# Kernel tuning notes

Measured on AMD Instinct MI355X. Metric: run time of the kernel, lower is better.

## Reference

```python
"""Two layers of a hybrid decoder trunk with parallel gated token mixers.

Each layer has two sandwich-normed, adaLN-modulated sub-layers:
  1. hybrid mixer: one combined input projection feeds three causal mixers
     (HGRN2 gated linear recurrence, dilated sliding-window attention with a
     shared T5 relative bias, Conformer convolution module). Each branch is
     projected to D_MODEL, merged with per-channel sigmoid gates, then one
     output projection.
  2. squared-ReLU MLP.
Inputs: x (BATCH, SEQ, D_MODEL), c (BATCH, D_MODEL), per-layer weights stacked
on a leading DEPTH axis, a shared relative-bias table (32, 12).
Output: (BATCH, SEQ, D_MODEL).
"""
import math
import jax, jax.numpy as jnp
from jax import lax
import numpy as np

D_MODEL = 2048
BATCH = 4
SEQ = 2048
DEPTH = 2

A_HEADS = 8
A_EXPAND = 128
A_HEAD_V = 128
A_WIDTH = A_HEADS * A_EXPAND
A_CHUNK = 16
B_GROUPS = ((128, 1), (512, 4), (2048, 16))
B_HEADS_PER_GROUP = 4
B_HEADS = B_HEADS_PER_GROUP * len(B_GROUPS)
B_HEAD_DIM = 64
B_WIDTH = B_HEADS * B_HEAD_DIM
B_OUT = B_HEADS_PER_GROUP * B_HEAD_DIM
C_WIDTH = 768
C_KERNEL = 31
REL_BUCKETS = 32
REL_MAX_DIST = 2048
D_FF = 4 * D_MODEL
N_BRANCH = 3
IN_SPLITS = (A_WIDTH, A_WIDTH, A_HEADS * A_HEAD_V, A_HEADS * A_HEAD_V,
             B_WIDTH, B_WIDTH, B_WIDTH, C_WIDTH, C_WIDTH)
IN_WIDTH = sum(IN_SPLITS)
EPS = 1e-6
MASK_VALUE = -1e30
TINY = 1e-30


def rms_norm(x, w):
    xf = x.astype(jnp.float32)
    y = xf * lax.rsqrt(jnp.mean(xf * xf, axis=-1, keepdims=True) + EPS)
    return (y * w).astype(x.dtype)


def layer_norm(x, g, b):
    xf = x.astype(jnp.float32)
    mu = jnp.mean(xf, axis=-1, keepdims=True)
    var = jnp.mean(jnp.square(xf - mu), axis=-1, keepdims=True)
    return ((xf - mu) * lax.rsqrt(var + EPS) * g + b).astype(x.dtype)


def split_cols(a, sizes):
    idx = [int(v) for v in np.cumsum(sizes)[:-1]]
    return jnp.split(a, idx, axis=-1)


def hgrn2_mixer(q_pre, f_pre, inp, og, lb, norm_w):
    """HGRN2: S_t = diag(f_t) S_{t-1} + (1-f_t) outer i_t ; o_t = S_t^T q_t, chunkwise.
    q_pre, f_pre: (B,S,H*K); inp, og: (B,S,H*V); lb: (H*K,); returns (B,S,H*V)."""
    f32 = jnp.float32
    Bsz, S, _ = q_pre.shape
    H, K, V, C = A_HEADS, A_EXPAND, A_HEAD_V, A_CHUNK
    N = S // C

    def chunks(a, d):
        return a.astype(f32).reshape(Bsz, N, C, H, d).transpose(0, 3, 1, 2, 4)

    lb = jnp.maximum(lb.astype(f32), 0.0).reshape(H, K)[None, :, None, None, :]
    z = chunks(f_pre, K)
    log_f = jnp.logaddexp(jnp.log(lb + TINY), jnp.log1p(-lb) + jax.nn.log_sigmoid(z))
    k = (1.0 - lb) * jax.nn.sigmoid(-z)
    q = jax.nn.silu(chunks(q_pre, K))
    v = chunks(inp, V)
    b = jnp.cumsum(log_f, axis=3)
    causal = jnp.tril(jnp.ones((C, C), bool))
    decay = jnp.exp(jnp.where(causal[:, :, None],
                              b[..., :, None, :] - b[..., None, :, :], MASK_VALUE))
    attn = jnp.einsum('bhntk,bhntsk,bhnsk->bhnts', q, decay, k)
    o = jnp.einsum('bhnts,bhnsv->bhntv', attn, v)
    b_last = b[..., -1, :]
    delta = jnp.einsum('bhnck,bhncv->bhnkv', k * jnp.exp(b_last[..., None, :] - b), v)

    def step(state, xs):
        dec, dlt = xs
        return dec[..., None] * state + dlt, state

    _, s_prev = lax.scan(step, jnp.zeros((Bsz, H, K, V), f32),
                         (jnp.moveaxis(jnp.exp(b_last), 2, 0), jnp.moveaxis(delta, 2, 0)))
    s_prev = jnp.moveaxis(s_prev, 0, 2)
    o = o + jnp.einsum('bhnck,bhnkv->bhncv', q * jnp.exp(b), s_prev)
    o = o.transpose(0, 2, 3, 1, 4).reshape(Bsz, S, H, V)
    o = rms_norm(o, norm_w) * jax.nn.silu(og.astype(f32).reshape(Bsz, S, H, V))
    return o.reshape(Bsz, S, H * V).astype(q_pre.dtype)


def t5_bucket(dist):
    """Causal T5 bucket of a non-negative distance."""
    exact = REL_BUCKETS // 2
    d = jnp.maximum(dist, 1).astype(jnp.float32)
    large = exact + (jnp.log(d / exact) / math.log(REL_MAX_DIST / exact)
                     * (REL_BUCKETS - exact)).astype(jnp.int32)
    return jnp.where(dist < exact, dist, jnp.clip(large, exact, REL_BUCKETS - 1))


def dilated_window_group(q, k, v, bias_tab, window, dil):
    """Query t attends keys t - j*dil, j = 0..window/dil. q,k,v: (B,S,H,Dh).
    Keys are gathered by stride into residue subsequences, then banded blocks.
    Returns output (B,S,H,Dh) and log softmax denominator (B,S,H)."""
    f32 = jnp.float32
    Bsz, S, H, Dh = q.shape
    J = window // dil
    Q = J
    L = S // dil
    nb = -(-L // Q)
    Lp = nb * Q

    def strided(a):
        a = a.reshape(Bsz, L, dil, H, Dh).transpose(0, 2, 1, 3, 4)
        return jnp.pad(a, ((0, 0), (0, 0), (0, Lp - L), (0, 0), (0, 0)))

    def band(a):
        a = jnp.pad(a, ((0, 0), (0, 0), (Q, 0), (0, 0), (0, 0))).reshape(Bsz, dil, nb + 1, Q, H, Dh)
        return jnp.concatenate([a[:, :, :-1], a[:, :, 1:]], axis=3)

    qb = strided(q).reshape(Bsz, dil, nb, Q, H, Dh)
    kb, vb = band(strided(k)), band(strided(v))
    steps = jnp.arange(Q)[:, None] + Q - jnp.arange(2 * Q)[None, :]
    key_pos = jnp.arange(nb)[:, None] * Q + jnp.arange(2 * Q)[None, :] - Q
    valid = ((steps >= 0) & (steps <= J))[None] & (key_pos >= 0)[:, None, :]
    bias = bias_tab[t5_bucket(jnp.clip(steps, 0, J) * dil)].transpose(2, 0, 1)
    logits = (jnp.einsum('brnqhd,brnkhd->brnhqk', qb, kb).astype(f32) * (Dh ** -0.5)
              + bias.astype(f32))
    logits = jnp.where(valid[None, None, :, None], logits, MASK_VALUE)
    m = jnp.max(logits, axis=-1, keepdims=True)
    p = jnp.exp(logits - m)
    z = jnp.sum(p, axis=-1, keepdims=True)
    o = jnp.einsum('brnhqk,brnkhd->brnqhd', p / z, vb.astype(f32))
    lse = (m + jnp.log(z))[..., 0]
    o = o.reshape(Bsz, dil, Lp, H, Dh)[:, :, :L].transpose(0, 2, 1, 3, 4).reshape(Bsz, S, H, Dh)
    lse = (lse.transpose(0, 1, 2, 4, 3).reshape(Bsz, dil, Lp, H)[:, :, :L]
           .transpose(0, 2, 1, 3).reshape(Bsz, S, H))
    return o, lse


def dilated_attention_mixer(q, k, v, rel_bias):
    """q,k,v: (B,S,B_WIDTH); group outputs combined per head slot by softmax denominators."""
    Bsz, S, _ = q.shape
    shp = (Bsz, S, B_HEADS, B_HEAD_DIM)
    q, k, v = q.reshape(shp), k.reshape(shp), v.reshape(shp)
    outs, lses = [], []
    for g, (window, dil) in enumerate(B_GROUPS):
        hs = slice(g * B_HEADS_PER_GROUP, (g + 1) * B_HEADS_PER_GROUP)
        o, lse = dilated_window_group(q[:, :, hs], k[:, :, hs], v[:, :, hs],
                                      rel_bias[:, hs], window, dil)
        outs.append(o)
        lses.append(lse)
    alpha = jax.nn.softmax(jnp.stack(lses, axis=0), axis=0)
    out = jnp.sum(alpha[..., None] * jnp.stack(outs, axis=0), axis=0)
    return out.reshape(Bsz, S, B_OUT).astype(q.dtype)


def conv_module(a, gate, conv_w, conv_b, ln_g, ln_b):
    """Conformer conv module body: GLU -> causal depthwise conv -> LayerNorm -> swish."""
    u = a * jax.nn.sigmoid(gate)
    y = lax.conv_general_dilated(u, conv_w[:, None, :], window_strides=(1,),
                                 padding=((C_KERNEL - 1, 0),),
                                 dimension_numbers=('NWC', 'WIO', 'NWC'),
                                 feature_group_count=C_WIDTH) + conv_b
    return jax.nn.silu(layer_norm(y, ln_g, ln_b))


def setup_inputs(seed: int = 0) -> dict:
    key = jax.random.key(seed)
    ks = jax.random.split(key, 26)
    f32 = jnp.float32

    def nrm(k, shape, scale):
        return jax.random.normal(k, shape, f32) * scale

    D = D_MODEL
    return {
        "x": nrm(ks[0], (BATCH, SEQ, D), 1.0),
        "c": nrm(ks[1], (BATCH, D), 1.0),
        "rel_bias": nrm(ks[2], (REL_BUCKETS, B_HEADS), 0.5),
        "hgrn_lb_logits": nrm(ks[3], (DEPTH, A_WIDTH), 1.0),
        "w_ada": nrm(ks[4], (DEPTH, D, 6 * D), 0.3 * D ** -0.5),
        "b_ada": nrm(ks[5], (DEPTH, 6 * D), 0.02),
        "mix_norm_pre": 1.0 + nrm(ks[6], (DEPTH, D), 0.05),
        "mix_norm_post": 1.0 + nrm(ks[7], (DEPTH, D), 0.05),
        "w_in": nrm(ks[8], (DEPTH, D, IN_WIDTH), D ** -0.5),
        "w_gate": nrm(ks[9], (DEPTH, D, N_BRANCH * D), D ** -0.5),
        "b_gate": nrm(ks[10], (DEPTH, N_BRANCH * D), 0.02),
        "hgrn_norm_w": 1.0 + nrm(ks[11], (DEPTH, A_HEAD_V), 0.05),
        "conv_w": nrm(ks[12], (DEPTH, C_KERNEL, C_WIDTH), C_KERNEL ** -0.5),
        "conv_b": nrm(ks[13], (DEPTH, C_WIDTH), 0.02),
        "conv_ln_g": 1.0 + nrm(ks[14], (DEPTH, C_WIDTH), 0.05),
        "conv_ln_b": nrm(ks[15], (DEPTH, C_WIDTH), 0.02),
        "w_a_out": nrm(ks[16], (DEPTH, A_HEADS * A_HEAD_V, D), (A_HEADS * A_HEAD_V) ** -0.5),
        "w_b_out": nrm(ks[17], (DEPTH, B_OUT, D), B_OUT ** -0.5),
        "w_c_out": nrm(ks[18], (DEPTH, C_WIDTH, D), C_WIDTH ** -0.5),
        "w_o": nrm(ks[19], (DEPTH, D, D), D ** -0.5),
        "mlp_norm_pre": 1.0 + nrm(ks[20], (DEPTH, D), 0.05),
        "mlp_norm_post": 1.0 + nrm(ks[21], (DEPTH, D), 0.05),
        "w_up": nrm(ks[22], (DEPTH, D, D_FF), D ** -0.5),
        "w_down": nrm(ks[23], (DEPTH, D_FF, D), D_FF ** -0.5),
    }


def reference(x, c, rel_bias, hgrn_lb_logits, w_ada, b_ada, mix_norm_pre, mix_norm_post,
              w_in, w_gate, b_gate, hgrn_norm_w, conv_w, conv_b, conv_ln_g, conv_ln_b,
              w_a_out, w_b_out, w_c_out, w_o, mlp_norm_pre, mlp_norm_post, w_up, w_down):
    Bsz, S, D = x.shape
    sm = jax.nn.softmax(hgrn_lb_logits.astype(jnp.float32), axis=0)
    lower_bounds = jnp.cumsum(sm, axis=0) - sm[0]
    c_act = jax.nn.silu(c)
    for l in range(DEPTH):
        mod = c_act @ w_ada[l] + b_ada[l]
        sh1, sc1, g1, sh2, sc2, g2 = jnp.split(mod[:, None, :], 6, axis=-1)

        h = rms_norm(x, mix_norm_pre[l]) * (1.0 + sc1) + sh1
        a_q, a_f, a_i, a_g, b_q, b_k, b_v, c_a, c_g = split_cols(h @ w_in[l], IN_SPLITS)
        ya = hgrn2_mixer(a_q, a_f, a_i, a_g, lower_bounds[l], hgrn_norm_w[l])
        yb = dilated_attention_mixer(b_q, b_k, b_v, rel_bias)
        yc = conv_module(c_a, c_g, conv_w[l], conv_b[l], conv_ln_g[l], conv_ln_b[l])
        gates = jax.nn.sigmoid(h @ w_gate[l] + b_gate[l]).reshape(Bsz, S, N_BRANCH, D)
        merged = (gates[:, :, 0] * (ya @ w_a_out[l])
                  + gates[:, :, 1] * (yb @ w_b_out[l])
                  + gates[:, :, 2] * (yc @ w_c_out[l]))
        x = x + g1 * rms_norm(merged @ w_o[l], mix_norm_post[l])

        h = rms_norm(x, mlp_norm_pre[l]) * (1.0 + sc2) + sh2
        y = jnp.square(jax.nn.relu(h @ w_up[l])) @ w_down[l]
        x = x + g2 * rms_norm(y, mlp_norm_post[l])
    return x
```

## Files before the change

kernel.hip:

```cpp
#include <hip/hip_runtime.h>
#include <cstdio>
#include <cstdint>

#ifndef PROBE_PHASE
#define PROBE_PHASE -1
#endif
#ifndef MK_ONE_LAUNCH
#define MK_ONE_LAUNCH 1
#endif

namespace pg8 {
#define PG8_LAS __attribute__((address_space(3)))
typedef unsigned short bf16_t;
typedef short bf16x8 __attribute__((ext_vector_type(8)));
typedef float f32x4 __attribute__((ext_vector_type(4)));
typedef unsigned u32x4 __attribute__((ext_vector_type(4)));
constexpr int BM = 256, BK = 64, HALF = 128, HTB = HALF * BK * 2, STAGE_BYTES = 8 * HTB, NXCD = 8, WGM = 4;

__host__ __device__ __forceinline__ int lds_byte(int r, int c) { const int st = (r >> 4) * 2 + (c >> 5), rr = r & 15, cc = c & 31, ob = rr * 64 + cc * 2; return st * 1024 + (ob ^ (((ob >> 9) & 1) << 5)); }
__host__ __device__ __forceinline__ void stage_rc(int b, int& R, int& C) { const int st = b / 1024, sb = b % 1024, swz = sb ^ (((sb >> 9) & 1) << 5); R = (st >> 1) * 16 + swz / 64; C = (st & 1) * 32 + (swz % 64) / 2; }
__host__ __device__ __forceinline__ int perm32(int rho) { const int n = rho >> 4, i = rho & 15; return 8 * (i >> 2) + 4 * n + (i & 3); }

struct Unit { int pm, pn, koff, nt, seg; };
struct Gemm { const bf16_t* A; const bf16_t* Bt; int lda, ldb; };

__device__ __forceinline__ void tile_of(int L, int nM, int nN, int& pm, int& pn) {
    const int nwg = nM * nN; int wgid = L;
    { const int q = nwg / NXCD, r = nwg % NXCD, xcd = wgid % NXCD, off = wgid / NXCD; wgid = (xcd < r ? xcd * (q + 1) : r * (q + 1) + (xcd - r) * q) + off; }
    const int nig = WGM * nN, gid = wgid / nig, fm = gid * WGM, gsz = (nM - fm) < WGM ? (nM - fm) : WGM;
    pm = fm + ((wgid % nig) % gsz); pn = (wgid % nig) / gsz;
}
struct StaticOrder {
    int nM, nN, nwg, G, c, nt;
    __device__ void init(int M, int N, int K, int G_, int c_) { nM = M / BM; nN = N / BM; nwg = nM * nN; G = G_; c = c_; nt = K / BK; }
    __device__ bool next(int i, Unit& u) const {
        const long L = (long)i * G + c; if (L >= nwg) return false;
        tile_of((int)L, nM, nN, u.pm, u.pn); u.koff = 0; u.nt = nt; u.seg = 0; return true;
    }
};
struct SegOrder3 {
    int nM, nN, nwg, G, c;
    __device__ void init(int M, int N, int G_, int c_) { nM = M / BM; nN = N / BM; nwg = nM * nN; G = G_; c = c_; }
    __device__ bool next(int i, Unit& u) const {
        const int ti = i / 3, seg = i - ti * 3; const long L = (long)ti * G + c; if (L >= nwg) return false;
        tile_of((int)L, nM, nN, u.pm, u.pn); u.seg = seg;
        u.koff = seg == 0 ? 0 : (seg == 1 ? 1024 : 1280); u.nt = seg == 0 ? 16 : (seg == 1 ? 4 : 12); return true;
    }
};

typedef __bf16 bf16x2_t __attribute__((ext_vector_type(2)));
__device__ __forceinline__ unsigned cvt_pk_bf16(float lo, float hi) { bf16x2_t v; v[0] = (__bf16)lo; v[1] = (__bf16)hi; return __builtin_bit_cast(unsigned, v); }
__device__ __forceinline__ float bf_lo(unsigned w) { return __uint_as_float(w << 16); }
__device__ __forceinline__ float bf_hi(unsigned w) { return __uint_as_float(w & 0xffff0000u); }
__device__ __forceinline__ float sigmoidf_fast(float x) { return __builtin_amdgcn_rcpf(1.0f + __expf(-x)); }

struct EpiF32 {
    static constexpr bool PERM = false, KEEP_ACC = false;
    float* C; int ldc;
    __device__ __forceinline__ void operator()(const f32x4 (&acc)[2][2][4][2], const Unit& u, int wr, int wc, int fr, int fq) const {
        const int row0 = u.pm * BM + wr * 64 + fr, col0 = u.pn * BM + wc * 32 + 4 * fq;
#pragma unroll
        for (int ai = 0; ai < 2; ++ai)
#pragma unroll
            for (int m = 0; m < 4; ++m) { float* rowp = C + (size_t)(row0 + ai * HALF + m * 16) * ldc + col0;
#pragma unroll
                for (int bj = 0; bj < 2; ++bj)
#pragma unroll
                    for (int n = 0; n < 2; ++n) *(f32x4*)(rowp + bj * HALF + n * 16) = acc[ai][bj][m][n]; }
    }
};
struct EpiBf16 {
    static constexpr bool PERM = true, KEEP_ACC = false;
    bf16_t* O; int ldc;
    __device__ __forceinline__ void operator()(const f32x4 (&acc)[2][2][4][2], const Unit& u, int wr, int wc, int fr, int fq) const {
        const int row0 = u.pm * BM + wr * 64 + fr, col0 = u.pn * BM + wc * 32 + 8 * fq;
#pragma unroll
        for (int ai = 0; ai < 2; ++ai)
#pragma unroll
            for (int m = 0; m < 4; ++m) { bf16_t* rowp = O + (size_t)(row0 + ai * HALF + m * 16) * ldc + col0;
#pragma unroll
                for (int bj = 0; bj < 2; ++bj) { const f32x4 v0 = acc[ai][bj][m][0], v1 = acc[ai][bj][m][1];
                    u32x4 w; w.x = cvt_pk_bf16(v0[0], v0[1]); w.y = cvt_pk_bf16(v0[2], v0[3]); w.z = cvt_pk_bf16(v1[0], v1[1]); w.w = cvt_pk_bf16(v1[2], v1[3]);
                    *(u32x4*)(rowp + bj * HALF) = w; } }
    }
};
struct EpiInGate {
    static constexpr bool PERM = true, KEEP_ACC = false;
    bf16_t* INP; bf16_t* GATES; const float* bgate;
    __device__ __forceinline__ void operator()(const f32x4 (&acc)[2][2][4][2], const Unit& u, int wr, int wc, int fr, int fq) const {
        const int row0 = u.pm * BM + wr * 64 + fr; const bool gate = u.pn >= 31;
        const int colt = (gate ? (u.pn - 31) : u.pn) * BM, ldc = gate ? 6144 : 7936; bf16_t* base = gate ? GATES : INP;
        const int col0 = colt + wc * 32 + 8 * fq;
        f32x4 bv[2][2];
#pragma unroll
        for (int bj = 0; bj < 2; ++bj)
#pragma unroll
            for (int n = 0; n < 2; ++n) bv[bj][n] = gate ? *(const f32x4*)(bgate + col0 + bj * HALF + 4 * n) : (f32x4){0.f, 0.f, 0.f, 0.f};
        if (u.pn >= 25 && u.pn < 31) {
            bf16_t* ub = INP + (size_t)row0 * 7936 + 6400 + (u.pn - 25) * 128 + wc * 32 + 8 * fq;
#pragma unroll
            for (int ai = 0; ai < 2; ++ai)
#pragma unroll
                for (int m = 0; m < 4; ++m) { f32x4 v0 = acc[ai][0][m][0], v1 = acc[ai][0][m][1]; const f32x4 g0 = acc[ai][1][m][0], g1 = acc[ai][1][m][1];
#pragma unroll
                    for (int j = 0; j < 4; ++j) { v0[j] *= sigmoidf_fast(g0[j]); v1[j] *= sigmoidf_fast(g1[j]); }
                    u32x4 w; w.x = cvt_pk_bf16(v0[0], v0[1]); w.y = cvt_pk_bf16(v0[2], v0[3]); w.z = cvt_pk_bf16(v1[0], v1[1]); w.w = cvt_pk_bf16(v1[2], v1[3]);
                    *(u32x4*)(ub + (size_t)(ai * HALF + m * 16) * 7936) = w; }
            return;
        }
        const int hact = (u.pn < 4 || (u.pn >= 12 && u.pn < 16)) ? 1 : ((u.pn >= 4 && u.pn < 8) ? 2 : 0);
#pragma unroll
        for (int ai = 0; ai < 2; ++ai)
#pragma unroll
            for (int m = 0; m < 4; ++m) { bf16_t* rowp = base + (size_t)(row0 + ai * HALF + m * 16) * ldc + col0;
#pragma unroll
                for (int bj = 0; bj < 2; ++bj) { f32x4 v0 = acc[ai][bj][m][0] + bv[bj][0], v1 = acc[ai][bj][m][1] + bv[bj][1];
                    if (hact == 1) {
#pragma unroll
                        for (int j = 0; j < 4; ++j) { v0[j] *= sigmoidf_fast(v0[j]); v1[j] *= sigmoidf_fast(v1[j]); } }
                    if (hact == 2) {
#pragma unroll
                        for (int j = 0; j < 4; ++j) { v0[j] = sigmoidf_fast(-v0[j]); v1[j] = sigmoidf_fast(-v1[j]); } }
                    if (gate) {
#pragma unroll
                        for (int j = 0; j < 4; ++j) { v0[j] = fmaxf(sigmoidf_fast(v0[j]), 1e-20f); v1[j] = fmaxf(sigmoidf_fast(v1[j]), 1e-20f); } }
                    u32x4 w; w.x = cvt_pk_bf16(v0[0], v0[1]); w.y = cvt_pk_bf16(v0[2], v0[3]); w.z = cvt_pk_bf16(v1[0], v1[1]); w.w = cvt_pk_bf16(v1[2], v1[3]);
                    *(u32x4*)(rowp + bj * HALF) = w; } }
    }
};
struct EpiRelu2 {
    static constexpr bool PERM = true, KEEP_ACC = false;
    bf16_t* O; int ldc;
    __device__ __forceinline__ void operator()(const f32x4 (&acc)[2][2][4][2], const Unit& u, int wr, int wc, int fr, int fq) const {
        const int row0 = u.pm * BM + wr * 64 + fr, col0 = u.pn * BM + wc * 32 + 8 * fq;
#pragma unroll
        for (int ai = 0; ai < 2; ++ai)
#pragma unroll
            for (int m = 0; m < 4; ++m) { bf16_t* rowp = O + (size_t)(row0 + ai * HALF + m * 16) * ldc + col0;
#pragma unroll
                for (int bj = 0; bj < 2; ++bj) { f32x4 v0 = acc[ai][bj][m][0], v1 = acc[ai][bj][m][1];
#pragma unroll
                    for (int j = 0; j < 4; ++j) { const float a = fmaxf(v0[j], 0.f), b = fmaxf(v1[j], 0.f); v0[j] = a * a; v1[j] = b * b; }
                    u32x4 w; w.x = cvt_pk_bf16(v0[0], v0[1]); w.y = cvt_pk_bf16(v0[2], v0[3]); w.z = cvt_pk_bf16(v1[0], v1[1]); w.w = cvt_pk_bf16(v1[2], v1[3]);
                    *(u32x4*)(rowp + bj * HALF) = w; } }
    }
};
struct EpiMerge {
    static constexpr bool PERM = true, KEEP_ACC = true;
    bf16_t* MERGED; const bf16_t* GATES;
    __device__ __forceinline__ void operator()(f32x4 (&acc)[2][2][4][2], const Unit& u, int wr, int wc, int fr, int fq) const {
        const int row0 = u.pm * BM + wr * 64 + fr, col0 = u.pn * BM + wc * 32 + 8 * fq; const int seg = u.seg;
#pragma unroll
        for (int ai = 0; ai < 2; ++ai)
#pragma unroll
            for (int m = 0; m < 4; ++m) { const size_t row = (size_t)(row0 + ai * HALF + m * 16);
#pragma unroll
                for (int bj = 0; bj < 2; ++bj) {
                    const bf16_t* gp = GATES + row * 6144 + col0 + bj * HALF;
                    f32x4& a0 = acc[ai][bj][m][0]; f32x4& a1 = acc[ai][bj][m][1];
                    if (seg != 2) {
                        const u32x4 gn = *(const u32x4*)(gp + seg * 2048), gd = *(const u32x4*)(gp + (seg + 1) * 2048);
                        a0[0] *= bf_lo(gn.x) * __builtin_amdgcn_rcpf(bf_lo(gd.x)); a0[1] *= bf_hi(gn.x) * __builtin_amdgcn_rcpf(bf_hi(gd.x));
                        a0[2] *= bf_lo(gn.y) * __builtin_amdgcn_rcpf(bf_lo(gd.y)); a0[3] *= bf_hi(gn.y) * __builtin_amdgcn_rcpf(bf_hi(gd.y));
                        a1[0] *= bf_lo(gn.z) * __builtin_amdgcn_rcpf(bf_lo(gd.z)); a1[1] *= bf_hi(gn.z) * __builtin_amdgcn_rcpf(bf_hi(gd.z));
                        a1[2] *= bf_lo(gn.w) * __builtin_amdgcn_rcpf(bf_lo(gd.w)); a1[3] *= bf_hi(gn.w) * __builtin_amdgcn_rcpf(bf_hi(gd.w));
                    } else {
                        const u32x4 g = *(const u32x4*)(gp + 2 * 2048);
                        u32x4 w; w.x = cvt_pk_bf16(a0[0] * bf_lo(g.x), a0[1] * bf_hi(g.x)); w.y = cvt_pk_bf16(a0[2] * bf_lo(g.y), a0[3] * bf_hi(g.y));
                        w.z = cvt_pk_bf16(a1[0] * bf_lo(g.z), a1[1] * bf_hi(g.z)); w.w = cvt_pk_bf16(a1[2] * bf_lo(g.w), a1[3] * bf_hi(g.w));
                        *(u32x4*)(MERGED + row * 2048 + col0 + bj * HALF) = w; } } }
    }
};

template <class Epi, class Sched, bool ALIGN_EPI = true>
__device__ __forceinline__ void gemm_phase(PG8_LAS unsigned char* lds, const Gemm g, const Sched& S, const Epi& E) {
    const int tid = threadIdx.x, wid = __builtin_amdgcn_readfirstlane(tid >> 6), lane = tid & 63, wr = wid >> 2, wc = wid & 3, fr = lane & 15, fq = lane >> 4;
    unsigned voffA[2], voffB[2];
#pragma unroll
    for (int i = 0; i < 2; ++i) { int R, C; stage_rc(tid * 16 + i * 8192, R, C); const int Rb = Epi::PERM ? ((R & ~31) + perm32(R & 31)) : R;
        voffA[i] = (unsigned)(R * g.lda + C) * 2u; voffB[i] = (unsigned)(Rb * g.ldb + C) * 2u; }
    const size_t kstep = (size_t)(BK * 2);
    const size_t hstepA = (size_t)HALF * g.lda * 2, hstepB = (size_t)HALF * g.ldb * 2;
    const size_t tstepA = 2 * hstepA, tstepB = 2 * hstepB;
    const unsigned ldsw = (unsigned)wid * 1024u;
    const int aoff = lds_byte(wr * 64 + fr, fq * 8), boff = lds_byte(wc * 32 + fr, fq * 8);
#define PG8_SA(b, h) (((b) * 2 + (h)) * HTB)
#define PG8_SB(b, h) ((4 + (b) * 2 + (h)) * HTB)
#define PG8_STAGE(bufoff, gbase, voff) do { _Pragma("unroll") for (int _i = 0; _i < 2; ++_i) \
        __builtin_amdgcn_global_load_lds((const unsigned*)((const char*)(gbase) + (voff)[_i]), (PG8_LAS unsigned*)(lds + (bufoff) + ldsw + _i * 8192), 16, 0, 0); } while (0)
#define PG8_LDA(dst, b, h) do { _Pragma("unroll") for (int m = 0; m < 4; ++m) _Pragma("unroll") for (int k = 0; k < 2; ++k) dst[m][k] = *(const PG8_LAS bf16x8*)(lds + PG8_SA(b, h) + aoff + m * 2048 + k * 1024); } while (0)
#define PG8_LDB(dst, b, h) do { _Pragma("unroll") for (int n = 0; n < 2; ++n) _Pragma("unroll") for (int k = 0; k < 2; ++k) dst[n][k] = *(const PG8_LAS bf16x8*)(lds + PG8_SB(b, h) + boff + n * 2048 + k * 1024); } while (0)
#define PG8_MMA(ai, bj, At, Bt) do { __builtin_amdgcn_s_setprio(1); _Pragma("unroll") for (int m = 0; m < 4; ++m) _Pragma("unroll") for (int n = 0; n < 2; ++n) _Pragma("unroll") for (int k = 0; k < 2; ++k) \
        acc[ai][bj][m][n] = __builtin_amdgcn_mfma_f32_16x16x32_bf16(Bt[n][k], At[m][k], acc[ai][bj][m][n], 0, 0, 0); __builtin_amdgcn_s_setprio(0); } while (0)
#define PG8_WAIT_V(n) asm volatile("s_waitcnt vmcnt(" #n ")" ::: "memory")
#define PG8_WAIT_L(n) asm volatile("s_waitcnt lgkmcnt(" #n ")" ::: "memory")
#define PG8_BAR __builtin_amdgcn_s_barrier()
#define PG8_SCHED __builtin_amdgcn_sched_barrier(0)
    Unit cur, nxt; int ui = 0;
    if (!S.next(0, cur)) return;
    f32x4 acc[2][2][4][2];
#pragma unroll
    for (int a = 0; a < 2; ++a)
#pragma unroll
        for (int b = 0; b < 2; ++b)
#pragma unroll
            for (int m = 0; m < 4; ++m)
#pragma unroll
                for (int n = 0; n < 2; ++n) acc[a][b][m][n] = (f32x4){0.f, 0.f, 0.f, 0.f};
    bf16x8 At[4][2], B0[2][2], B1[2][2];
    const char* cA = (const char*)g.A + (size_t)cur.pm * tstepA + (size_t)cur.koff * 2; const char* cB = (const char*)g.Bt + (size_t)cur.pn * tstepB + (size_t)cur.koff * 2;
    PG8_STAGE(PG8_SB(0, 0), cB, voffB); PG8_STAGE(PG8_SB(0, 1), cB + hstepB, voffB); PG8_STAGE(PG8_SA(0, 0), cA, voffA); PG8_STAGE(PG8_SA(0, 1), cA + hstepA, voffA);
    if (wr == 1) PG8_BAR;
    PG8_WAIT_V(2); PG8_BAR;
    PG8_STAGE(PG8_SB(1, 0), cB + kstep, voffB); PG8_STAGE(PG8_SA(1, 0), cA + kstep, voffA); PG8_STAGE(PG8_SB(1, 1), cB + hstepB + kstep, voffB);
    PG8_WAIT_V(6); PG8_BAR;
    for (;;) {
        const bool has_next = S.next(ui + 1, nxt);
        const char* nA = has_next ? (const char*)g.A + (size_t)nxt.pm * tstepA + (size_t)nxt.koff * 2 : cA;
        const char* nB = has_next ? (const char*)g.Bt + (size_t)nxt.pn * tstepB + (size_t)nxt.koff * 2 : cB;
        const int nt = cur.nt;
        for (int t = 0; t < nt; t += 2) {
            const bool last = (t == nt - 2);
            const char* a1 = cA + (size_t)(t + 1) * kstep;
            const char* a2 = last ? nA : cA + (size_t)(t + 2) * kstep; const char* b2 = last ? nB : cB + (size_t)(t + 2) * kstep;
            const char* a3 = a2 + kstep; const char* b3 = b2 + kstep;
            PG8_LDB(B0, 0, 0); PG8_LDB(B1, 0, 1); PG8_SCHED; PG8_LDA(At, 0, 0); PG8_STAGE(PG8_SA(1, 1), a1 + hstepA, voffA);
            PG8_WAIT_V(8); PG8_WAIT_L(0); PG8_BAR; PG8_MMA(0, 0, At, B0); PG8_MMA(0, 1, At, B1); PG8_BAR; PG8_SCHED;
            PG8_LDA(At, 0, 1); PG8_STAGE(PG8_SB(0, 0), b2, voffB); PG8_STAGE(PG8_SB(0, 1), b2 + hstepB, voffB); PG8_STAGE(PG8_SA(0, 0), a2, voffA);
            PG8_WAIT_V(8); PG8_WAIT_L(0); PG8_BAR; PG8_MMA(1, 0, At, B0); PG8_MMA(1, 1, At, B1); PG8_BAR; PG8_SCHED;
            PG8_LDB(B0, 1, 0); PG8_LDB(B1, 1, 1); PG8_SCHED; PG8_LDA(At, 1, 0); PG8_STAGE(PG8_SA(0, 1), a2 + hstepA, voffA);
            PG8_WAIT_V(8); PG8_WAIT_L(0); PG8_BAR; PG8_MMA(0, 0, At, B0); PG8_MMA(0, 1, At, B1); PG8_BAR; PG8_SCHED;
            PG8_LDA(At, 1, 1); PG8_STAGE(PG8_SB(1, 0), b3, voffB); PG8_STAGE(PG8_SB(1, 1), b3 + hstepB, voffB); PG8_STAGE(PG8_SA(1, 0), a3, voffA);
            PG8_WAIT_V(8); PG8_WAIT_L(0); PG8_BAR; PG8_MMA(1, 0, At, B0); PG8_MMA(1, 1, At, B1); PG8_BAR; PG8_SCHED;
        }
        if constexpr (ALIGN_EPI) { if (wr == 0) PG8_BAR; }
        E(acc, cur, wr, wc, fr, fq);
        if (!has_next) break;
        if (!(Epi::KEEP_ACC && nxt.seg != 0)) {
#pragma unroll
        for (int a = 0; a < 2; ++a)
#pragma unroll
            for (int b = 0; b < 2; ++b)
#pragma unroll
                for (int m = 0; m < 4; ++m)
#pragma unroll
                    for (int n = 0; n < 2; ++n) acc[a][b][m][n] = (f32x4){0.f, 0.f, 0.f, 0.f};
        }
        cur = nxt; cA = nA; cB = nB; ++ui;
        if constexpr (ALIGN_EPI) { if (wr == 1) PG8_BAR; }
    }
    PG8_WAIT_V(0);
    if constexpr (!ALIGN_EPI) { if (wr == 0) PG8_BAR; }
    PG8_BAR;
#undef PG8_SA
#undef PG8_SB
#undef PG8_STAGE
#undef PG8_LDA
#undef PG8_LDB
#undef PG8_MMA
#undef PG8_WAIT_V
#undef PG8_WAIT_L
#undef PG8_BAR
#undef PG8_SCHED
}
}

constexpr int NWAVES = 8, NTHREADS = 512;
constexpr int DM = 2048, NB = 4, SEQ = 2048, M = NB * SEQ, DEPTH = 2, DFF = 8192;
constexpr int NIN = 7936, NGATE = 6144, N1 = NIN + NGATE;
constexpr int OFF_AQ = 0, OFF_AF = 1024, OFF_AI = 2048, OFF_AG = 3072, OFF_BQ = 4096, OFF_BK = 4864, OFF_BV = 5632, OFF_CA = 6400, OFF_CG = 7168;
constexpr int YC_A = 0, YC_B = 1024, YC_C = 1280;
constexpr float EPS = 1e-6f;

constexpr size_t MiB = 1u << 20;
constexpr size_t WS_CTL = 0, CTL_ZERO_BYTES = 1 * MiB;
constexpr size_t WS_MOD = 1 * MiB;
constexpr size_t WS_LB = WS_MOD + 512 * 1024;
constexpr size_t WS_BIAS = WS_LB + 16 * 1024;
constexpr size_t WS_W = 2 * MiB, W_LAYER = 135 * MiB;
constexpr size_t WO_CAT1 = 0, WO_CAT2 = 55 * MiB, WO_O = 63 * MiB, WO_UP = 71 * MiB, WO_DOWN = 103 * MiB;
constexpr size_t WS_H = 272 * MiB;
constexpr size_t WS_INP = 304 * MiB;
constexpr size_t WS_GATES = 428 * MiB;
constexpr size_t WS_U = WS_INP;
constexpr size_t WS_YCAT = 524 * MiB;
constexpr size_t WS_MPART = 556 * MiB;
constexpr size_t WS_Y = WS_MPART;
constexpr size_t WS_MERGED = 620 * MiB;
constexpr size_t WS_ATTO = 652 * MiB;
constexpr size_t WS_ATTL = 676 * MiB;
constexpr size_t WS_HDEC = 676 * MiB + 512 * 1024;
constexpr size_t WS_HSTATE = WS_MPART;
constexpr size_t WS_END = 677 * MiB;

constexpr int G1_GEMM_CUS = 220;
constexpr int LDS_BYTES = 147456;
constexpr int RING_OFF = 0, MISC_OFF = LDS_BYTES - 256;

#define GAS __attribute__((address_space(1)))
#define LAS __attribute__((address_space(3)))
typedef unsigned short bf16;
typedef unsigned v4u __attribute__((ext_vector_type(4)));
typedef unsigned v2u __attribute__((ext_vector_type(2)));
typedef float f32x4 __attribute__((ext_vector_type(4)));
typedef float f32x2 __attribute__((ext_vector_type(2)));
typedef GAS unsigned gu32;
#define RLX_AGENT __ATOMIC_RELAXED, __HIP_MEMORY_SCOPE_AGENT
#define LDS_WAIT() asm volatile("s_waitcnt lgkmcnt(0)" ::: "memory")
__device__ __forceinline__ unsigned f2bf(float f) { unsigned u = __builtin_bit_cast(unsigned, f); return (u + 0x7fffu + ((u >> 16) & 1u)) >> 16; }
typedef __bf16 bf16x2_t __attribute__((ext_vector_type(2)));
__device__ __forceinline__ unsigned pk2(float lo, float hi) { bf16x2_t v; v[0] = (__bf16)lo; v[1] = (__bf16)hi; return __builtin_bit_cast(unsigned, v); }
__device__ __forceinline__ float bf2f(bf16 b) { return __uint_as_float(((unsigned)b) << 16); }
__device__ __forceinline__ float bflo(unsigned w) { return __uint_as_float(w << 16); }
__device__ __forceinline__ float bfhi(unsigned w) { return __uint_as_float(w & 0xffff0000u); }
__device__ __forceinline__ float sigm(float x) { return __builtin_amdgcn_rcpf(1.0f + __expf(-x)); }

#define XB_TMO      128
#define XB_XCNT(j)  (256  + 64 * (j))
#define XB_XSUB(j)  (1280 + 64 * (j))
#define XB_XGEN(j)  (2304 + 64 * (j))
#define XB_TOP      3328
#define XB_TOPGEN   3392
#define XCD_BAR_WORDS 3456
#define XB_SPIN_CAP (1u << 22)
__device__ __forceinline__ unsigned xb_ld(unsigned* p)              { return __hip_atomic_load(p, __ATOMIC_RELAXED, __HIP_MEMORY_SCOPE_AGENT); }
__device__ __forceinline__ unsigned xb_add(unsigned* p, unsigned v) { return __hip_atomic_fetch_add(p, v, __ATOMIC_RELAXED, __HIP_MEMORY_SCOPE_AGENT); }
__device__ __forceinline__ unsigned xb_xcc_id() { return (unsigned)__builtin_amdgcn_s_getreg((3 << 11) | 20) & 0xFu; }
#define XB_SPIN(cond, bar) do { unsigned _sp = 0; while (cond) { __builtin_amdgcn_s_sleep(1); \
    if ((++_sp & 255u) == 0u) { if (xb_ld(&(bar)[XB_TMO])) break; if (_sp > XB_SPIN_CAP) { atomicAdd(&(bar)[XB_TMO], 1u); break; } } } } while (0)
struct XcdBarrier { unsigned* bar; unsigned x; volatile LAS unsigned* st; };
__device__ __forceinline__ XcdBarrier xcd_barrier_post(unsigned* bar, volatile LAS unsigned* st) {
    XcdBarrier b; b.bar = bar; b.x = xb_xcc_id(); b.st = st;
    if (threadIdx.x == 0) (void)xb_add(&bar[XB_XCNT(b.x)], 1u);
    return b;
}
__device__ __forceinline__ void xcd_barrier_complete(unsigned* bar, unsigned x, unsigned& nloc, unsigned& nx) {
    const unsigned G = gridDim.x * gridDim.y * gridDim.z;
    unsigned sum, cnt, mine, sp = 0u;
    for (;;) {
        sum = 0u; cnt = 0u; mine = 0u;
#pragma unroll
        for (unsigned j = 0; j < 16; ++j) { const unsigned c = xb_ld(&bar[XB_XCNT(j)]); sum += c; cnt += (c > 0u) ? 1u : 0u; mine = (j == x) ? c : mine; }
        if (sum == G) break;
        __builtin_amdgcn_s_sleep(1);
        if ((++sp & 255u) == 0u) { if (xb_ld(&bar[XB_TMO])) break; if (sp > XB_SPIN_CAP) { atomicAdd(&bar[XB_TMO], 1u); break; } }
    }
    nloc = mine > 0u ? mine : 1u; nx = cnt > 0u ? cnt : 1u;
}
__device__ __forceinline__ void xcd_barrier(const XcdBarrier& b) {
    asm volatile("s_waitcnt vmcnt(0)" ::: "memory");
    __syncthreads();
    if (threadIdx.x == 0) {
        unsigned* bar = b.bar;
        __builtin_amdgcn_s_waitcnt(0);
        unsigned nloc = b.st[0], nx = b.st[1];
        if (nloc == 0u) { xcd_barrier_complete(bar, b.x, nloc, nx); b.st[0] = nloc; b.st[1] = nx; }
        const unsigned old = xb_add(&bar[XB_XSUB(b.x)], 1u);
        const unsigned gen = old / nloc;
        if (old + 1u == (gen + 1u) * nloc) {
            __builtin_amdgcn_fence(__ATOMIC_RELEASE, "agent");
            asm volatile("s_waitcnt vmcnt(0)" ::: "memory");
            const unsigned og = xb_add(&bar[XB_TOP], 1u);
            const unsigned tg = og / nx;
            if (og + 1u == (tg + 1u) * nx) xb_add(&bar[XB_TOPGEN], 1u);
            else XB_SPIN(xb_ld(&bar[XB_TOPGEN]) == tg, bar);
            __builtin_amdgcn_fence(__ATOMIC_ACQUIRE, "agent");
            xb_add(&bar[XB_XGEN(b.x)], 1u);
            asm volatile("s_waitcnt vmcnt(0)" ::: "memory");
        } else {
            XB_SPIN(xb_ld(&bar[XB_XGEN(b.x)]) == gen, bar);
            __builtin_amdgcn_fence(__ATOMIC_ACQUIRE, "agent");
            asm volatile("s_waitcnt vmcnt(0)" ::: "memory");
        }
    }
    __syncthreads();
}

struct Args { const float* in[24]; float* out; unsigned char* ws; int ph_lo, ph_hi; };
enum { IN_X = 0, IN_C, IN_RELB, IN_LBL, IN_WADA, IN_BADA, IN_NPRE, IN_NPOST, IN_WIN, IN_WGATE, IN_BGATE, IN_HNW, IN_CW, IN_CB, IN_CLG, IN_CLB,
       IN_WA, IN_WB, IN_WC, IN_WO, IN_MPRE, IN_MPOST, IN_WUP, IN_WDOWN };

struct Frame {
    LAS unsigned char* lds;
    int tid, lane, wave, G, bid;
    const Args* a;
    unsigned char* ws;
};

__device__ __forceinline__ float dpp_add(float v, const int ctrl_sel) {
    int x;
    if (ctrl_sel == 0) x = __builtin_amdgcn_update_dpp(0, __float_as_int(v), 0xB1, 0xf, 0xf, false);
    else if (ctrl_sel == 1) x = __builtin_amdgcn_update_dpp(0, __float_as_int(v), 0x4E, 0xf, 0xf, false);
    else if (ctrl_sel == 2) x = __builtin_amdgcn_update_dpp(0, __float_as_int(v), 0x141, 0xf, 0xf, false);
    else x = __builtin_amdgcn_update_dpp(0, __float_as_int(v), 0x140, 0xf, 0xf, false);
    return v + __int_as_float(x);
}
__device__ __forceinline__ float wave_sum(float v) {
    v = dpp_add(v, 0); v = dpp_add(v, 1); v = dpp_add(v, 2); v = dpp_add(v, 3);
    const float s0 = __int_as_float(__builtin_amdgcn_readlane(__float_as_int(v), 0)), s1 = __int_as_float(__builtin_amdgcn_readlane(__float_as_int(v), 16));
    const float s2 = __int_as_float(__builtin_amdgcn_readlane(__float_as_int(v), 32)), s3 = __int_as_float(__builtin_amdgcn_readlane(__float_as_int(v), 48));
    return (s0 + s1) + (s2 + s3);
}

struct TrItem { const float* src; bf16* dst; int N, ldt; };
__device__ __forceinline__ void tr_load(const TrItem& t, f32x4 (&v)[16], int lane) {
    const float* src = t.src + (size_t)(16 * (lane >> 4)) * t.N + 4 * (lane & 15);
#pragma unroll
    for (int i = 0; i < 16; ++i) v[i] = __builtin_nontemporal_load((const GAS f32x4*)(src + (size_t)i * t.N));
}
__device__ __forceinline__ void tr_finish(const TrItem& t, const f32x4 (&v)[16], LAS unsigned char* scr, int lane) {
    const int q = lane >> 4, p = lane & 15;
#pragma unroll
    for (int c = 0; c < 4; ++c) {
        v4u lo, hi;
        lo.x = pk2(v[0][c], v[1][c]); lo.y = pk2(v[2][c], v[3][c]); lo.z = pk2(v[4][c], v[5][c]); lo.w = pk2(v[6][c], v[7][c]);
        hi.x = pk2(v[8][c], v[9][c]); hi.y = pk2(v[10][c], v[11][c]); hi.z = pk2(v[12][c], v[13][c]); hi.w = pk2(v[14][c], v[15][c]);
        LAS unsigned char* d = scr + (4 * p + c) * 144 + q * 32;
        *(LAS v4u*)d = lo; *(LAS v4u*)(d + 16) = hi; }
    LDS_WAIT(); asm volatile("" ::: "memory");
#pragma unroll
    for (int j = 0; j < 8; ++j) { const int n = (lane >> 3) + 8 * j, ch = lane & 7;
        const v4u o = *(const LAS v4u*)(scr + n * 144 + ch * 16);
        *(GAS v4u*)(t.dst + (size_t)n * t.ldt + 8 * ch) = o; }
    LDS_WAIT(); asm volatile("" ::: "memory");
}

constexpr int TR_IN = 32 * 124, TR_GATE = 32 * 96, TR_A = 16 * 32, TR_B = 4 * 32, TR_C = 12 * 32, TR_O = 32 * 32, TR_UP = 32 * 128, TR_DOWN = 128 * 32;
constexpr int TR_PER_LAYER = TR_IN + TR_GATE + TR_A + TR_B + TR_C + TR_O + TR_UP + TR_DOWN, TR_FIRST = TR_IN + TR_GATE;
constexpr int PREP_ITEMS = (G1_GEMM_CUS < 256) ? TR_FIRST : 2 * TR_PER_LAYER;
__device__ __forceinline__ TrItem tr_decode(Frame& F, int it) {
    const Args& A = *F.a;
    const int l = it / TR_PER_LAYER; int r = it % TR_PER_LAYER;
    unsigned char* wl = F.ws + WS_W + (size_t)l * W_LAYER;
    const float* W; int N, ldt, row_off = 0, col_off = 0; bf16* WT;
    if (r < TR_IN) { W = A.in[IN_WIN] + (size_t)l * 2048 * NIN; N = NIN; WT = (bf16*)(wl + WO_CAT1); ldt = 2048; }
    else if ((r -= TR_IN) < TR_GATE) { W = A.in[IN_WGATE] + (size_t)l * 2048 * NGATE; N = NGATE; WT = (bf16*)(wl + WO_CAT1); ldt = 2048; row_off = NIN; }
    else if ((r -= TR_GATE) < TR_A) { W = A.in[IN_WA] + (size_t)l * 1024 * 2048; N = 2048; WT = (bf16*)(wl + WO_CAT2); ldt = 2048; }
    else if ((r -= TR_A) < TR_B) { W = A.in[IN_WB] + (size_t)l * 256 * 2048; N = 2048; WT = (bf16*)(wl + WO_CAT2); ldt = 2048; col_off = 1024; }
    else if ((r -= TR_B) < TR_C) { W = A.in[IN_WC] + (size_t)l * 768 * 2048; N = 2048; WT = (bf16*)(wl + WO_CAT2); ldt = 2048; col_off = 1280; }
    else if ((r -= TR_C) < TR_O) { W = A.in[IN_WO] + (size_t)l * 2048 * 2048; N = 2048; WT = (bf16*)(wl + WO_O); ldt = 2048; }
    else if ((r -= TR_O) < TR_UP) { W = A.in[IN_WUP] + (size_t)l * 2048 * 8192; N = 8192; WT = (bf16*)(wl + WO_UP); ldt = 2048; }
    else { r -= TR_UP; W = A.in[IN_WDOWN] + (size_t)l * 8192 * 2048; N = 2048; WT = (bf16*)(wl + WO_DOWN); ldt = 8192; }
    const int nblk = N / 64, kb = r / nblk, nb = r % nblk;
    int drow = row_off + 64 * nb;
    if (N == NIN && 64 * nb >= OFF_CA) {
        const int isg = (64 * nb >= OFF_CG) ? 1 : 0, ch = 64 * nb - (isg ? OFF_CG : OFF_CA);
        drow = OFF_CA + 256 * (ch >> 7) + 128 * isg + (ch & 127); }
    TrItem t; t.src = W + (size_t)(64 * kb) * N + 64 * nb; t.dst = WT + (size_t)drow * ldt + col_off + 64 * kb; t.N = N; t.ldt = ldt; return t;
}
__device__ __forceinline__ void transposes(Frame& F, int gw, int ngw, int lo_item, int hi_item) {
    LAS unsigned char* scr = F.lds + F.wave * 16384;
    for (int it = lo_item + gw; it < hi_item; it += 2 * ngw) {
        const bool two = (it + ngw) < hi_item;
        const TrItem t0 = tr_decode(F, it), t1 = tr_decode(F, two ? it + ngw : it);
        f32x4 v0[16], v1[16];
        tr_load(t0, v0, F.lane); if (two) tr_load(t1, v1, F.lane);
        tr_finish(t0, v0, scr, F.lane); if (two) tr_finish(t1, v1, scr, F.lane);
    }
}

__device__ __forceinline__ void gemv_items(Frame& F, int first, int last, int cb, int ncb) {
    const Args& A = *F.a;
    float* MOD = (float*)(F.ws + WS_MOD);
    LAS float* cact = (LAS float*)(F.lds);
    LAS float* red = (LAS float*)(F.lds + 32768);
    __syncthreads();
    for (int e = F.tid; e < 4 * 2048; e += NTHREADS) { const float c = A.in[IN_C][e]; cact[e] = c * sigm(c); }
    __syncthreads();
    for (int it = first + cb; it < last; it += ncb) {
        const int l = it / 384, cg = it % 384, c4 = F.tid & 7, kk = F.tid >> 3;
        const float* W = A.in[IN_WADA] + (size_t)l * 2048 * 12288 + cg * 32 + c4 * 4;
        float acc[4][4];
#pragma unroll
        for (int b = 0; b < 4; ++b)
#pragma unroll
            for (int j = 0; j < 4; ++j) acc[b][j] = 0.f;
#pragma unroll 1
        for (int k0 = kk; k0 < 2048; k0 += 64 * 16) {
            f32x4 wv[16];
#pragma unroll
            for (int u = 0; u < 16; ++u) wv[u] = __builtin_nontemporal_load((const GAS f32x4*)(W + (size_t)(k0 + 64 * u) * 12288));
#pragma unroll
            for (int u = 0; u < 16; ++u) {
#pragma unroll
                for (int b = 0; b < 4; ++b) { const float cv = cact[b * 2048 + k0 + 64 * u];
#pragma unroll
                    for (int j = 0; j < 4; ++j) acc[b][j] += cv * wv[u][j]; } }
        }
#pragma unroll
        for (int b = 0; b < 4; ++b)
#pragma unroll
            for (int j = 0; j < 4; ++j) red[(kk * 8 + c4) * 16 + b * 4 + j] = acc[b][j];
        __syncthreads();
        if (F.tid < 128) { const int b = F.tid >> 5, col = F.tid & 31, cc4 = col >> 2, j = col & 3; float sacc = 0.f;
            for (int q = 0; q < 64; ++q) sacc += red[(q * 8 + cc4) * 16 + b * 4 + j];
            MOD[((size_t)l * 4 + b) * 12288 + cg * 32 + col] = sacc + A.in[IN_BADA][l * 12288 + cg * 32 + col]; }
        __syncthreads();
    }
}
#ifndef GEMV_FIRST_ITEMS
#define GEMV_FIRST_ITEMS 768
#endif
constexpr int GEMV_FIRST = GEMV_FIRST_ITEMS, GEMV_ALL = 768;
__device__ __forceinline__ void prep_phase(Frame& F) {
    const Args& A = *F.a;
    float* LB = (float*)(F.ws + WS_LB); float* BT = (float*)(F.ws + WS_BIAS);
    gemv_items(F, 0, (G1_GEMM_CUS < 256) ? GEMV_FIRST : GEMV_ALL, F.bid, F.G);
    if (F.bid == F.G - 1) {
        for (int k = F.tid; k < 1024; k += NTHREADS) {
            const float a0 = A.in[IN_LBL][k], a1 = A.in[IN_LBL][1024 + k], mx = fmaxf(a0, a1), e0 = expf(a0 - mx), e1 = expf(a1 - mx), s0 = e0 / (e0 + e1), s1 = e1 / (e0 + e1);
            LB[k] = fmaxf(s0 - s0, 0.f); LB[1024 + k] = fmaxf((s0 + s1) - s0, 0.f);
        }
        for (int e = F.tid; e < 3 * 4 * 129; e += NTHREADS) {
            const int g = e / (4 * 129), r = e % (4 * 129), sl = r / 129, j = r % 129; const int dil = g == 0 ? 1 : (g == 1 ? 4 : 16);
            const int dist = j * dil; int bucket;
            if (dist < 16) bucket = dist; else { const float dd = (float)dist; int large = 16 + (int)(logf(dd / 16.0f) / logf(128.0f) * 16.0f); bucket = large < 16 ? 16 : (large > 31 ? 31 : large); }
            BT[(g * 4 + sl) * 132 + j] = A.in[IN_RELB][bucket * 12 + g * 4 + sl];
        }
    }
    __syncthreads();
    transposes(F, F.bid * NWAVES + F.wave, F.G * NWAVES, 0, PREP_ITEMS);
}

__device__ __forceinline__ void norm_phase(Frame& F, const float* xin, float* xout, const bf16* y, const float* g  , const float* wpost,
                                           const float* wpre, const float* sc, const float* sh, bf16* H) {
    const int gw = F.bid * NWAVES + F.wave, NGW = F.G * NWAVES;
    for (int m0 = 2 * gw; m0 < M; m0 += 2 * NGW) {
        const int b = m0 / SEQ;
        f32x4 v[2][8]; v4u yw[2][4];
#pragma unroll
        for (int r = 0; r < 2; ++r) { const GAS f32x4* xr = (const GAS f32x4*)(xin + (size_t)(m0 + r) * DM) + 2 * F.lane;
#pragma unroll
            for (int j = 0; j < 4; ++j) { v[r][2 * j] = xr[128 * j]; v[r][2 * j + 1] = xr[128 * j + 1]; }
            if (y) { const GAS v4u* yr = (const GAS v4u*)(y + (size_t)(m0 + r) * DM) + F.lane;
#pragma unroll
                for (int j = 0; j < 4; ++j) yw[r][j] = yr[64 * j]; } }
#pragma unroll
        for (int r = 0; r < 2; ++r) {
            const int m = m0 + r;
            if (y) {
                f32x4 yv[8]; float ss = 0.f;
#pragma unroll
                for (int j = 0; j < 4; ++j) { const v4u w = yw[r][j]; yv[2 * j] = (f32x4){bflo(w.x), bfhi(w.x), bflo(w.y), bfhi(w.y)}; yv[2 * j + 1] = (f32x4){bflo(w.z), bfhi(w.z), bflo(w.w), bfhi(w.w)}; }
#pragma unroll
                for (int j = 0; j < 8; ++j) ss += (yv[j].x * yv[j].x + yv[j].y * yv[j].y) + (yv[j].z * yv[j].z + yv[j].w * yv[j].w);
                const float rr = __builtin_amdgcn_rsqf(wave_sum(ss) * (1.0f / DM) + EPS);
#pragma unroll
                for (int j = 0; j < 8; ++j) { const int col = 8 * F.lane + 512 * (j >> 1) + 4 * (j & 1);
                    const f32x4 gg = *(const GAS f32x4*)(g + (size_t)b * 12288 + col), wp = *(const GAS f32x4*)(wpost + col);
                    v[r][j] = v[r][j] + gg * (yv[j] * rr * wp); }
            }
            if (xout) { GAS f32x4* xo = (GAS f32x4*)(xout + (size_t)m * DM) + 2 * F.lane;
#pragma unroll
                for (int j = 0; j < 4; ++j) { xo[128 * j] = v[r][2 * j]; xo[128 * j + 1] = v[r][2 * j + 1]; } }
            if (wpre) {
                float ss = 0.f;
#pragma unroll
                for (int j = 0; j < 8; ++j) ss += (v[r][j].x * v[r][j].x + v[r][j].y * v[r][j].y) + (v[r][j].z * v[r][j].z + v[r][j].w * v[r][j].w);
                const float rr = __builtin_amdgcn_rsqf(wave_sum(ss) * (1.0f / DM) + EPS);
                GAS v4u* ho = (GAS v4u*)(H + (size_t)m * DM) + F.lane;
#pragma unroll
                for (int j = 0; j < 4; ++j) { const int col = 8 * F.lane + 512 * j; v4u o;
                    { const f32x4 wp = *(const GAS f32x4*)(wpre + col), s1 = *(const GAS f32x4*)(sc + (size_t)b * 12288 + col), s0 = *(const GAS f32x4*)(sh + (size_t)b * 12288 + col);
                      const f32x4 h = (v[r][2 * j] * rr * wp) * (s1 + 1.0f) + s0; o.x = pk2(h.x, h.y); o.y = pk2(h.z, h.w); }
                    { const f32x4 wp = *(const GAS f32x4*)(wpre + col + 4), s1 = *(const GAS f32x4*)(sc + (size_t)b * 12288 + col + 4), s0 = *(const GAS f32x4*)(sh + (size_t)b * 12288 + col + 4);
                      const f32x4 h = (v[r][2 * j + 1] * rr * wp) * (s1 + 1.0f) + s0; o.z = pk2(h.x, h.y); o.w = pk2(h.z, h.w); }
                    ho[64 * j] = o; }
            }
        }
    }
}

__device__ __forceinline__ void conv_phase(Frame& F, int l, bf16* YC) {
    const Args& A = *F.a;
    const bf16* INP = (const bf16*)(F.ws + WS_INP);
    const float* CW = A.in[IN_CW] + (size_t)l * 31 * 768; const float* CB = A.in[IN_CB] + l * 768; const float* LG = A.in[IN_CLG] + l * 768; const float* LBt = A.in[IN_CLB] + l * 768;
    LAS float* U = (LAS float*)(F.lds);
    LAS float* red = (LAS float*)(F.lds + 46 * 768 * 4);
    LAS float* fin = red + 6 * 32;
    for (int it = F.bid; it < 512; it += F.G) {
        const int b = it >> 7, t0 = (it & 127) * 16;
        __syncthreads();
#pragma unroll 1
        for (int q0 = 0; q0 < 9; q0 += 3) {
            v4u aw[3];
#pragma unroll
            for (int q = 0; q < 3; ++q) { const int e = F.tid + (q0 + q) * NTHREADS, r = e / 96, c8 = (e - r * 96) * 8, t = t0 - 30 + r;
                aw[q] = (v4u){0u, 0u, 0u, 0u};
                if (e < 46 * 96 && t >= 0) aw[q] = *(const GAS v4u*)(INP + ((size_t)b * SEQ + t) * NIN + OFF_CA + c8); }
#pragma unroll
            for (int q = 0; q < 3; ++q) { const int e = F.tid + (q0 + q) * NTHREADS, r = e / 96, c8 = (e - r * 96) * 8;
                if (e < 46 * 96) { const f32x4 u0 = (f32x4){bflo(aw[q].x), bfhi(aw[q].x), bflo(aw[q].y), bfhi(aw[q].y)}, u1 = (f32x4){bflo(aw[q].z), bfhi(aw[q].z), bflo(aw[q].w), bfhi(aw[q].w)};
                    *(LAS f32x4*)(U + r * 768 + c8) = u0; *(LAS f32x4*)(U + r * 768 + c8 + 4) = u1; } }
        }
        __syncthreads();
        const bool act = F.tid < 384; const int c0 = act ? 2 * F.tid : 0;
        float acc[16][2];
        {
            float w[31][2];
#pragma unroll
            for (int j = 0; j < 31; ++j) { w[j][0] = CW[j * 768 + c0]; w[j][1] = CW[j * 768 + c0 + 1]; }
            const float b0 = CB[c0], b1 = CB[c0 + 1];
#pragma unroll
            for (int tt = 0; tt < 16; ++tt) { acc[tt][0] = b0; acc[tt][1] = b1; }
#pragma unroll
            for (int r = 0; r < 46; ++r) {
                const float u0 = U[r * 768 + c0], u1 = U[r * 768 + c0 + 1];
#pragma unroll
                for (int tt = 0; tt < 16; ++tt) { const int j = r - tt; if (j >= 0 && j <= 30) { acc[tt][0] += u0 * w[j][0]; acc[tt][1] += u1 * w[j][1]; } }
            }
        }
#pragma unroll
        for (int tt = 0; tt < 16; ++tt) {
            float sv = act ? (acc[tt][0] + acc[tt][1]) : 0.f, qv = act ? (acc[tt][0] * acc[tt][0] + acc[tt][1] * acc[tt][1]) : 0.f;
            sv = wave_sum(sv); qv = wave_sum(qv);
            if (F.lane == 0 && F.wave < 6) { red[F.wave * 32 + tt] = sv; red[F.wave * 32 + 16 + tt] = qv; }
        }
        __syncthreads();
        if (F.tid < 16) { float ts = 0.f, tq = 0.f;
#pragma unroll
            for (int w = 0; w < 6; ++w) { ts += red[w * 32 + F.tid]; tq += red[w * 32 + 16 + F.tid]; }
            const float mu = ts * (1.0f / 768.f), var = tq * (1.0f / 768.f) - mu * mu;
            fin[F.tid * 2] = mu; fin[F.tid * 2 + 1] = __builtin_amdgcn_rsqf(var + EPS); }
        __syncthreads();
        if (act) { int c0v = c0; asm volatile("" : "+v"(c0v));
            const float g0 = LG[c0v], g1 = LG[c0v + 1], bb0 = LBt[c0v], bb1 = LBt[c0v + 1];
            GAS unsigned* op = (GAS unsigned*)(YC + ((size_t)b * SEQ + t0) * DM + YC_C + c0v);
#pragma unroll
            for (int tt = 0; tt < 16; ++tt) { const f32x2 mr = *(const LAS f32x2*)(fin + tt * 2);
                const float a0 = (acc[tt][0] - mr.x) * mr.y * g0 + bb0, a1 = (acc[tt][1] - mr.x) * mr.y * g1 + bb1;
                op[tt * (DM / 2)] = pk2(a0 * sigm(a0), a1 * sigm(a1)); } }
    }
}

typedef short s16x4 __attribute__((ext_vector_type(4)));
typedef short s16x8 __attribute__((ext_vector_type(8)));
constexpr int ATT_KS = 144, ATT_VS = 160;
constexpr int ATT_K_OFF = 0, ATT_V_OFF = 256 * ATT_KS, ATT_B_OFF = ATT_V_OFF + 272 * ATT_VS;
typedef short v4i16_t __attribute__((ext_vector_type(4)));
__device__ __forceinline__ s16x4 lds_tr16(LAS unsigned char* p) { return __builtin_bit_cast(s16x4, __builtin_amdgcn_ds_read_tr16_b64_v4i16((LAS v4i16_t*)p)); }
struct AttItem { int g, b, s, r, qb, head, dil; };
__device__ __forceinline__ AttItem att_decode(int it) {
    AttItem a; a.g = it >> 8; const int rem = it & 255; a.b = rem >> 6; a.s = (rem >> 4) & 3; const int rq = rem & 15;
    const int dsh = 2 * a.g, nqbsh = 4 - dsh; a.dil = 1 << dsh;
    a.r = rq >> nqbsh; a.qb = rq & ((1 << nqbsh) - 1); a.head = 4 * a.g + a.s; return a;
}
__device__ __forceinline__ void att_load(Frame& F, const AttItem& a, v4u (&kv)[4], v4u (&vv)[4], v4u (&qv)[2], float& bs) {
    const bf16* INP = (const bf16*)(F.ws + WS_INP); const float* BT = (const float*)(F.ws + WS_BIAS);
#pragma unroll
    for (int i = 0; i < 4; ++i) { const int row = (F.tid >> 3) + 64 * i, ch = F.tid & 7; const int lp = 128 * (a.qb - 1) + row;
        kv[i] = (v4u){0u, 0u, 0u, 0u}; vv[i] = kv[i];
        if (lp >= 0) { const size_t ro = ((size_t)a.b * SEQ + (size_t)lp * a.dil + a.r) * NIN + a.head * 64 + ch * 8;
            kv[i] = *(const GAS v4u*)(INP + ro + OFF_BK); vv[i] = *(const GAS v4u*)(INP + ro + OFF_BV); } }
    const int lq = 128 * a.qb + 16 * F.wave + (F.lane & 15); const size_t qrow = (size_t)a.b * SEQ + (size_t)lq * a.dil + a.r;
#pragma unroll
    for (int ks = 0; ks < 2; ++ks) qv[ks] = *(const GAS v4u*)(INP + qrow * NIN + OFF_BQ + a.head * 64 + ks * 32 + (F.lane >> 4) * 8);
    bs = (F.tid < 129) ? BT[(a.g * 4 + a.s) * 132 + F.tid] : 0.f;
}
__device__ __forceinline__ void attn_phase(Frame& F) {
    float* AO = (float*)(F.ws + WS_ATTO); float* AL = (float*)(F.ws + WS_ATTL);
    LAS unsigned char* Ks = F.lds + ATT_K_OFF; LAS unsigned char* Vs = F.lds + ATT_V_OFF; LAS float* Bs = (LAS float*)(F.lds + ATT_B_OFF);
    const int w = F.wave, qcol = F.lane & 15, g4 = F.lane >> 4;
    int it = F.bid;
    if (it >= 768) return;
    AttItem cur = att_decode(it);
    v4u kvr[4], vvr[4], qvr[2]; float bsr;
    att_load(F, cur, kvr, vvr, qvr, bsr);
    for (; it < 768; it += F.G) {
        const int g = cur.g, b = cur.b, s = cur.s, r = cur.r, qb = cur.qb, dil = cur.dil;
        __syncthreads();
#pragma unroll
        for (int i = 0; i < 4; ++i) { const int row = (F.tid >> 3) + 64 * i, ch = F.tid & 7;
            *(LAS v4u*)(Ks + row * ATT_KS + ch * 16) = kvr[i]; *(LAS v4u*)(Vs + row * ATT_VS + ch * 16) = vvr[i]; }
        if (F.tid < 128) *(LAS v4u*)(Vs + (256 + (F.tid >> 3)) * ATT_VS + (F.tid & 7) * 16) = (v4u){0u, 0u, 0u, 0u};
        if (F.tid < 129) Bs[F.tid] = bsr;
        const int lq = 128 * qb + 16 * w + qcol; const size_t qrow = (size_t)b * SEQ + (size_t)lq * dil + r;
        s16x8 qf[2];
#pragma unroll
        for (int ks = 0; ks < 2; ++ks) qf[ks] = __builtin_bit_cast(s16x8, qvr[ks]);
        __syncthreads();
        if (it + F.G < 768) { cur = att_decode(it + F.G); att_load(F, cur, kvr, vvr, qvr, bsr); }
        float sc[9][4];
#pragma unroll
        for (int i = 0; i < 9; ++i) {
            pg8::f32x4 a4 = (pg8::f32x4){0.f, 0.f, 0.f, 0.f};
#pragma unroll
            for (int ks = 0; ks < 2; ++ks) { const s16x8 kf = *(const LAS s16x8*)(Ks + (16 * (w + i) + qcol) * ATT_KS + ks * 64 + g4 * 16);
                a4 = __builtin_amdgcn_mfma_f32_16x16x32_bf16(kf, qf[ks], a4, 0, 0, 0); }
#pragma unroll
            for (int rg = 0; rg < 4; ++rg) { const int keyrow = 4 * g4 + rg; const int j = 128 - 16 * i + qcol - keyrow;
                const int lp = 128 * (qb - 1) + 16 * (w + i) + keyrow;
                const bool valid = (j >= 0) && (j <= 128) && (lp >= 0);
                const float bias = Bs[valid ? j : 0];
                sc[i][rg] = valid ? (a4[rg] * 0.125f + bias) : -1e30f; }
        }
        float mx = -1e30f;
#pragma unroll
        for (int i = 0; i < 9; ++i)
#pragma unroll
            for (int rg = 0; rg < 4; ++rg) mx = fmaxf(mx, sc[i][rg]);
        mx = fmaxf(mx, __shfl_xor(mx, 16)); mx = fmaxf(mx, __shfl_xor(mx, 32));
        float z = 0.f; unsigned pp[10][2];
#pragma unroll
        for (int i = 0; i < 9; ++i) { float p[4];
#pragma unroll
            for (int rg = 0; rg < 4; ++rg) { p[rg] = __expf(sc[i][rg] - mx); z += p[rg]; }
            pp[i][0] = pk2(p[0], p[1]); pp[i][1] = pk2(p[2], p[3]); }
        pp[9][0] = 0u; pp[9][1] = 0u;
        z += __shfl_xor(z, 16); z += __shfl_xor(z, 32);
        pg8::f32x4 oa[4];
#pragma unroll
        for (int dt = 0; dt < 4; ++dt) oa[dt] = (pg8::f32x4){0.f, 0.f, 0.f, 0.f};
#pragma unroll
        for (int c = 0; c < 5; ++c) {
            v4u pw; pw.x = pp[2 * c][0]; pw.y = pp[2 * c][1]; pw.z = pp[2 * c + 1][0]; pw.w = pp[2 * c + 1][1];
            const s16x8 pf = __builtin_bit_cast(s16x8, pw);
#pragma unroll
            for (int dt = 0; dt < 4; ++dt) {
                LAS unsigned char* va = Vs + (16 * (w + 2 * c) + 4 * g4 + (qcol >> 2)) * ATT_VS + (16 * dt + 4 * (qcol & 3)) * 2;
                const s16x4 v0 = lds_tr16(va), v1 = lds_tr16(va + 16 * ATT_VS);
                const s16x8 vf = (s16x8){v0[0], v0[1], v0[2], v0[3], v1[0], v1[1], v1[2], v1[3]};
                oa[dt] = __builtin_amdgcn_mfma_f32_16x16x32_bf16(vf, pf, oa[dt], 0, 0, 0);
            }
        }
        const float iz = 1.0f / z;
        float* op = AO + ((size_t)g * M + qrow) * 256 + s * 64 + 4 * g4;
#pragma unroll
        for (int dt = 0; dt < 4; ++dt) *(GAS f32x4*)(op + 16 * dt) = oa[dt] * iz;
        if (g4 == 0) AL[((size_t)g * M + qrow) * 4 + s] = mx + __logf(z);
    }
}
__device__ __forceinline__ void attn_combine_phase(Frame& F, bf16* YC) {
    const float* AO = (const float*)(F.ws + WS_ATTO); const float* AL = (const float*)(F.ws + WS_ATTL);
    for (int id = F.bid * NTHREADS + F.tid; id < M * 32; id += F.G * NTHREADS) {
        const int c8 = id & 31, row = id >> 5, s = c8 >> 3;
        const float l0 = AL[((size_t)0 * M + row) * 4 + s], l1 = AL[((size_t)1 * M + row) * 4 + s], l2 = AL[((size_t)2 * M + row) * 4 + s];
        const float mx = fmaxf(l0, fmaxf(l1, l2)); const float e0 = __expf(l0 - mx), e1 = __expf(l1 - mx), e2 = __expf(l2 - mx), inv = 1.0f / (e0 + e1 + e2);
        f32x4 a = (f32x4){0.f, 0.f, 0.f, 0.f}, bq = a;
        { const GAS f32x4* p = (const GAS f32x4*)(AO + ((size_t)0 * M + row) * 256 + c8 * 8); a = a + p[0] * (e0 * inv); bq = bq + p[1] * (e0 * inv); }
        { const GAS f32x4* p = (const GAS f32x4*)(AO + ((size_t)1 * M + row) * 256 + c8 * 8); a = a + p[0] * (e1 * inv); bq = bq + p[1] * (e1 * inv); }
        { const GAS f32x4* p = (const GAS f32x4*)(AO + ((size_t)2 * M + row) * 256 + c8 * 8); a = a + p[0] * (e2 * inv); bq = bq + p[1] * (e2 * inv); }
        v4u o; o.x = pk2(a.x, a.y); o.y = pk2(a.z, a.w); o.z = pk2(bq.x, bq.y); o.w = pk2(bq.z, bq.w);
        *(GAS v4u*)(YC + (size_t)row * DM + YC_B + c8 * 8) = o;
    }
}


constexpr int HG_QD = 0, HG_KINV = 17408, HG_KDT = 34816, HG_VS = 52224, HG_DEC = 70656, HG_O = 72704;
__device__ __forceinline__ s16x4 pack4(float a, float b, float c, float d) { v2u w; w.x = pk2(a, b); w.y = pk2(c, d); return __builtin_bit_cast(s16x4, w); }
template <bool OUT> __device__ __forceinline__ void hgrn_group_phase(Frame& F, int l, bf16* YC) {
    const Args& A = *F.a;
    const bf16* INP = (const bf16*)(F.ws + WS_INP);
    float* HS = (float*)(F.ws + WS_HSTATE); float* HD = (float*)(F.ws + WS_HDEC);
    const float* LB = (const float*)(F.ws + WS_LB) + l * 1024; const float* NW = A.in[IN_HNW] + l * 128;
    LAS unsigned char* QD = F.lds + HG_QD; LAS unsigned char* KINV = F.lds + HG_KINV; LAS unsigned char* KDT = F.lds + HG_KDT; LAS unsigned char* VS = F.lds + HG_VS;
    LAS float* DEC = (LAS float*)(F.lds + HG_DEC); LAS float* OB = (LAS float*)(F.lds + HG_O);
    const int w = F.wave, li = F.lane & 15, g4 = F.lane >> 4;
    const int pk = F.tid & 127, pi = F.tid >> 7;
    for (int it = F.bid; it < 256; it += F.G) {
        const int bh = it >> 3, grp = it & 7, b = bh >> 3, h = bh & 7;
        pg8::f32x4 R[8];
#pragma unroll
        for (int kb = 0; kb < 8; ++kb) R[kb] = (pg8::f32x4){0.f, 0.f, 0.f, 0.f};
        if (OUT && grp > 0) {
            const float* hs = HS + (size_t)(bh * 8) * 16384 + (size_t)(4 * g4) * 128 + 16 * w + li; const float* dj = HD + (size_t)(bh * 8) * 128 + 4 * g4;
            float nx[8][4]; f32x4 nd[8];
#pragma unroll
            for (int kb = 0; kb < 8; ++kb) { nd[kb] = *(const GAS f32x4*)(dj + 16 * kb);
#pragma unroll
                for (int rg = 0; rg < 4; ++rg) nx[kb][rg] = hs[(16 * kb + rg) * 128]; }
#pragma unroll 1
            for (int j = 0; j < grp; ++j) {
                float cx[8][4]; f32x4 cd[8];
#pragma unroll
                for (int kb = 0; kb < 8; ++kb) { cd[kb] = nd[kb];
#pragma unroll
                    for (int rg = 0; rg < 4; ++rg) cx[kb][rg] = nx[kb][rg]; }
                if (j + 1 < grp) { hs += 16384; dj += 128;
#pragma unroll
                    for (int kb = 0; kb < 8; ++kb) { nd[kb] = *(const GAS f32x4*)(dj + 16 * kb);
#pragma unroll
                        for (int rg = 0; rg < 4; ++rg) nx[kb][rg] = hs[(16 * kb + rg) * 128]; } }
#pragma unroll
                for (int kb = 0; kb < 8; ++kb)
#pragma unroll
                    for (int rg = 0; rg < 4; ++rg) R[kb][rg] = cd[kb][rg] * R[kb][rg] + cx[kb][rg];
            }
        }
        float decp = 1.0f;
        const float lbk = LB[h * 128 + pk];
#pragma unroll 1
        for (int c4 = 0; c4 < 4; ++c4) {
            const size_t row0 = (size_t)b * SEQ + 256 * grp + 64 * c4;
            __syncthreads();
#pragma unroll
            for (int i = 0; i < 2; ++i) { const int e = F.tid + 512 * i, r = e >> 4, ch = e & 15;
                *(LAS v4u*)(VS + r * 288 + ch * 16) = *(const GAS v4u*)(INP + (row0 + r) * NIN + OFF_AI + h * 128 + ch * 8); }
            {
                float c[16], kk[16], qs[16];
                bf16 zr[16], qr[16];
#pragma unroll
                for (int t = 0; t < 16; ++t) { const size_t ro = (row0 + 16 * pi + t) * NIN + h * 128 + pk; zr[t] = INP[ro + OFF_AF]; if (OUT) qr[t] = INP[ro + OFF_AQ]; }
                float run = 1.f;
#pragma unroll
                for (int t = 0; t < 16; ++t) { const float kt = (1.f - lbk) * bf2f(zr[t]); const float f = 1.f - kt; run *= f; c[t] = run; kk[t] = kt;
                    qs[t] = f;
                }
                DEC[pi * 128 + pk] = c[15];
                {
                    float sx[16]; float suf = 1.f;
#pragma unroll
                    for (int t = 15; t >= 0; --t) { sx[t] = suf; suf *= qs[t]; }
#pragma unroll
                    for (int t = 0; t < 16; t += 4) {
                        const s16x4 kd = pack4(kk[t] * sx[t], kk[t + 1] * sx[t + 1], kk[t + 2] * sx[t + 2], kk[t + 3] * sx[t + 3]);
                        *(LAS s16x4*)(KDT + pk * 136 + pi * 32 + t * 2) = kd; }
                }
                if (OUT) {
#pragma unroll
                    for (int t = 0; t < 16; t += 2) {
                        const float q0 = bf2f(qr[t]), q1 = bf2f(qr[t + 1]);
                        const unsigned qd2 = pk2(q0 * c[t], q1 * c[t + 1]);
                        const unsigned ki2 = pk2(kk[t] * __builtin_amdgcn_rcpf(fmaxf(c[t], 1e-35f)), kk[t + 1] * __builtin_amdgcn_rcpf(fmaxf(c[t + 1], 1e-35f)));
                        *(LAS bf16*)(QD + (16 * pi + t) * 272 + pk * 2) = (bf16)(qd2 & 0xffffu); *(LAS bf16*)(QD + (16 * pi + t + 1) * 272 + pk * 2) = (bf16)(qd2 >> 16);
                        *(LAS bf16*)(KINV + (16 * pi + t) * 272 + pk * 2) = (bf16)(ki2 & 0xffffu); *(LAS bf16*)(KINV + (16 * pi + t + 1) * 272 + pk * 2) = (bf16)(ki2 >> 16); }
                }
            }
            unsigned ogw[8];
            if (OUT) {
#pragma unroll
                for (int q8 = 0; q8 < 8; ++q8) ogw[q8] = *(const GAS unsigned*)(INP + (row0 + 8 * w + q8) * NIN + OFF_AG + h * 128 + 2 * F.lane);
            }
            __syncthreads();
            if (!OUT && F.tid < 128) decp *= (DEC[F.tid] * DEC[128 + F.tid]) * (DEC[256 + F.tid] * DEC[384 + F.tid]);
#pragma unroll 1
            for (int i = 0; i < 4; ++i) {
                const s16x4 vf = lds_tr16(VS + (16 * i + 4 * g4 + (li >> 2)) * 288 + (16 * w + 4 * (li & 3)) * 2);
                if (OUT) {
                    pg8::f32x4 ad = (pg8::f32x4){0.f, 0.f, 0.f, 0.f}; s16x4 qf[8];
#pragma unroll
                    for (int kb = 0; kb < 8; ++kb) { const s16x4 kf = *(const LAS s16x4*)(KINV + (16 * i + li) * 272 + (16 * kb + 4 * g4) * 2);
                        qf[kb] = *(const LAS s16x4*)(QD + (16 * i + li) * 272 + (16 * kb + 4 * g4) * 2);
                        ad = __builtin_amdgcn_mfma_f32_16x16x16bf16_1k(kf, qf[kb], ad, 0, 0, 0); }
#pragma unroll
                    for (int rg = 0; rg < 4; ++rg) if (4 * g4 + rg > li) ad[rg] = 0.f;
                    const s16x4 adf = pack4(ad[0], ad[1], ad[2], ad[3]);
                    pg8::f32x4 oT = __builtin_amdgcn_mfma_f32_16x16x16bf16_1k(vf, adf, (pg8::f32x4){0.f, 0.f, 0.f, 0.f}, 0, 0, 0);
#pragma unroll
                    for (int kb = 0; kb < 8; ++kb) { const s16x4 rf = pack4(R[kb][0], R[kb][1], R[kb][2], R[kb][3]);
                        oT = __builtin_amdgcn_mfma_f32_16x16x16bf16_1k(rf, qf[kb], oT, 0, 0, 0); }
                    *(LAS pg8::f32x4*)(OB + (16 * i + li) * 132 + 16 * w + 4 * g4) = oT;
                }
#pragma unroll
                for (int kb = 0; kb < 8; ++kb) { const pg8::f32x4 dv = *(const LAS pg8::f32x4*)(DEC + i * 128 + 16 * kb + 4 * g4);
                    const s16x4 kdf = *(const LAS s16x4*)(KDT + (16 * kb + li) * 136 + i * 32 + g4 * 8);
                    R[kb] = __builtin_amdgcn_mfma_f32_16x16x16bf16_1k(kdf, vf, R[kb] * dv, 0, 0, 0); }
            }
            if (OUT) {
                const float nw0 = NW[2 * F.lane], nw1 = NW[2 * F.lane + 1];
                __syncthreads();
#pragma unroll
                for (int q8 = 0; q8 < 8; ++q8) { const int t = 8 * w + q8; const size_t row = row0 + t;
                    const float o1 = OB[t * 132 + 2 * F.lane], o2 = OB[t * 132 + 2 * F.lane + 1];
                    const float r = __builtin_amdgcn_rsqf(wave_sum(o1 * o1 + o2 * o2) * (1.0f / 128.f) + EPS);
                    const float g1 = bflo(ogw[q8]), g2 = bfhi(ogw[q8]);
                    *(GAS unsigned*)(YC + row * DM + YC_A + h * 128 + 2 * F.lane) = pk2(o1 * r * nw0 * g1, o2 * r * nw1 * g2); }
            }
        }
        if (!OUT) {
            float* hs = HS + (size_t)it * 16384 + (size_t)(4 * g4) * 128 + 16 * w + li;
#pragma unroll
            for (int kb = 0; kb < 8; ++kb)
#pragma unroll
                for (int rg = 0; rg < 4; ++rg) hs[(16 * kb + rg) * 128] = R[kb][rg];
            if (F.tid < 128) HD[(size_t)it * 128 + F.tid] = decp;
        }
    }
}

constexpr int N_PHASES = 2 + 9 * DEPTH;
#define IN(p) (lo <= (p) && (p) < hi)
#define SEAM(p) do { if ((p) + 1 < hi) xcd_barrier(bar); } while (0)
template <int L> __device__ __forceinline__ void layer_phases(Frame& F, const Args& args, const int lo, const int hi, const XcdBarrier& bar) {
    constexpr int P0 = 2 + 9 * L;
    if (IN(P0 + 0)) {
        unsigned char* wl = F.ws + WS_W + (size_t)L * W_LAYER;
        const int NG = (L == 0 && F.G > G1_GEMM_CUS) ? G1_GEMM_CUS : F.G;
        if (F.bid < NG) {
            pg8::Gemm g{(const bf16*)(F.ws + WS_H), (const bf16*)(wl + WO_CAT1), DM, DM}; pg8::StaticOrder S; S.init(M, N1, DM, NG, F.bid);
            pg8::EpiInGate E{(bf16*)(F.ws + WS_INP), (bf16*)(F.ws + WS_GATES), args.in[IN_BGATE] + L * NGATE};
            pg8::gemm_phase<pg8::EpiInGate, pg8::StaticOrder>(F.lds + RING_OFF, g, S, E);
        } else if (L == 0) { if (GEMV_FIRST < GEMV_ALL) gemv_items(F, GEMV_FIRST, GEMV_ALL, F.bid - NG, F.G - NG); transposes(F, (F.bid - NG) * NWAVES + F.wave, (F.G - NG) * NWAVES, TR_FIRST, 2 * TR_PER_LAYER); }
        SEAM(P0 + 0);
    }
    if (IN(P0 + 1)) {
        hgrn_group_phase<false>(F, L, nullptr); __syncthreads(); attn_phase(F); __syncthreads(); conv_phase(F, L, (bf16*)(F.ws + WS_YCAT));
        SEAM(P0 + 1);
    }
    if (IN(P0 + 2)) {
        hgrn_group_phase<true>(F, L, (bf16*)(F.ws + WS_YCAT)); __syncthreads(); attn_combine_phase(F, (bf16*)(F.ws + WS_YCAT));
        SEAM(P0 + 2);
    }
    if (IN(P0 + 3)) {
        unsigned char* wl = F.ws + WS_W + (size_t)L * W_LAYER;
        pg8::Gemm g{(const bf16*)(F.ws + WS_YCAT), (const bf16*)(wl + WO_CAT2), DM, DM}; pg8::SegOrder3 S; S.init(M, DM, F.G, F.bid);
        pg8::EpiMerge E{(bf16*)(F.ws + WS_MERGED), (const bf16*)(F.ws + WS_GATES)};
        pg8::gemm_phase<pg8::EpiMerge, pg8::SegOrder3>(F.lds + RING_OFF, g, S, E);
        SEAM(P0 + 3);
    }
    if (IN(P0 + 4)) {
        unsigned char* wl = F.ws + WS_W + (size_t)L * W_LAYER;
        pg8::Gemm g{(const bf16*)(F.ws + WS_MERGED), (const bf16*)(wl + WO_O), DM, DM}; pg8::StaticOrder S; S.init(M, DM, DM, F.G, F.bid);
        pg8::EpiBf16 E{(bf16*)(F.ws + WS_Y), DM};
        pg8::gemm_phase<pg8::EpiBf16, pg8::StaticOrder>(F.lds + RING_OFF, g, S, E);
        SEAM(P0 + 4);
    }
    if (IN(P0 + 5)) {
        const float* modl = (const float*)(F.ws + WS_MOD) + (size_t)L * 4 * 12288;
        norm_phase(F, L == 0 ? args.in[IN_X] : args.out, args.out, (const bf16*)(F.ws + WS_Y), modl + 2 * 2048, args.in[IN_NPOST] + L * DM, args.in[IN_MPRE] + L * DM, modl + 4 * 2048, modl + 3 * 2048, (bf16*)(F.ws + WS_H));
        SEAM(P0 + 5);
    }
    if (IN(P0 + 6)) {
        unsigned char* wl = F.ws + WS_W + (size_t)L * W_LAYER;
        pg8::Gemm g{(const bf16*)(F.ws + WS_H), (const bf16*)(wl + WO_UP), DM, DM}; pg8::StaticOrder S; S.init(M, DFF, DM, F.G, F.bid);
        pg8::EpiRelu2 E{(bf16*)(F.ws + WS_U), DFF};
        pg8::gemm_phase<pg8::EpiRelu2, pg8::StaticOrder>(F.lds + RING_OFF, g, S, E);
        SEAM(P0 + 6);
    }
    if (IN(P0 + 7)) {
        unsigned char* wl = F.ws + WS_W + (size_t)L * W_LAYER;
        pg8::Gemm g{(const bf16*)(F.ws + WS_U), (const bf16*)(wl + WO_DOWN), DFF, DFF}; pg8::StaticOrder S; S.init(M, DM, DFF, F.G, F.bid);
        pg8::EpiBf16 E{(bf16*)(F.ws + WS_Y), DM};
        pg8::gemm_phase<pg8::EpiBf16, pg8::StaticOrder>(F.lds + RING_OFF, g, S, E);
        SEAM(P0 + 7);
    }
    if (IN(P0 + 8)) {
        const float* modl = (const float*)(F.ws + WS_MOD) + (size_t)L * 4 * 12288;
        const float* modn = (const float*)(F.ws + WS_MOD) + (size_t)(L + 1) * 4 * 12288;
        constexpr bool lastl = (L == DEPTH - 1);
        norm_phase(F, args.out, args.out, (const bf16*)(F.ws + WS_Y), modl + 5 * 2048, args.in[IN_MPOST] + L * DM, lastl ? nullptr : args.in[IN_NPRE] + (lastl ? 0 : (L + 1)) * DM, modn + 1 * 2048, modn + 0 * 2048, (bf16*)(F.ws + WS_H));
        SEAM(P0 + 8);
    }
}
__global__ void __launch_bounds__(NTHREADS, 2) mk_fwd(Args args) {
    extern __shared__ __attribute__((aligned(16))) unsigned char lds[];
    Frame F;
    F.lds = (LAS unsigned char*)lds; F.tid = threadIdx.x; F.lane = F.tid & 63; F.wave = __builtin_amdgcn_readfirstlane(F.tid >> 6);
    F.G = gridDim.x; F.bid = blockIdx.x; F.a = &args; F.ws = args.ws;
    volatile LAS unsigned* MISC = (volatile LAS unsigned*)(F.lds + MISC_OFF);
    if (F.tid < 32) MISC[F.tid] = 0u;
    __syncthreads();
    const int lo = args.ph_lo, hi = args.ph_hi;
    XcdBarrier bar; bar.bar = (unsigned*)(F.ws + WS_CTL) + 4096; bar.x = 0; bar.st = nullptr;
    if (hi - lo > 1) bar = xcd_barrier_post((unsigned*)(F.ws + WS_CTL) + 4096, MISC + 8);
    if (IN(0)) { prep_phase(F); SEAM(0); }
    if (IN(1)) { const float* MOD = (const float*)(F.ws + WS_MOD);
        norm_phase(F, args.in[IN_X], nullptr, nullptr, nullptr, nullptr, args.in[IN_NPRE], MOD + 1 * 2048, MOD + 0 * 2048, (bf16*)(F.ws + WS_H)); SEAM(1); }
    layer_phases<0>(F, args, lo, hi, bar);
    layer_phases<1>(F, args, lo, hi, bar);
}

extern "C" void kernel_launch(void* const* d_in, const int* in_sizes, int n_in, void* d_out, int out_size, void* d_ws, size_t ws_size, hipStream_t stream) {
    static int grid = 0;
    if (grid == 0) {
        if (n_in != 24 || out_size != M * DM || ws_size < WS_END) { fprintf(stderr, "kernel_launch: unexpected problem (n_in %d, out %d, ws %zu)\n", n_in, out_size, ws_size); grid = -1; return; }
        int dev = 0, cus = 0, per_cu = 0;
        if (hipGetDevice(&dev) != hipSuccess || hipDeviceGetAttribute(&cus, hipDeviceAttributeMultiprocessorCount, dev) != hipSuccess) { grid = -1; return; }
        if (hipFuncSetAttribute((const void*)mk_fwd, hipFuncAttributeMaxDynamicSharedMemorySize, LDS_BYTES) != hipSuccess) { fprintf(stderr, "kernel_launch: hipFuncSetAttribute failed\n"); grid = -1; return; }
        if (hipOccupancyMaxActiveBlocksPerMultiprocessor(&per_cu, (const void*)mk_fwd, NTHREADS, LDS_BYTES) != hipSuccess || per_cu < 1) { fprintf(stderr, "kernel_launch: occupancy query says %d blocks/CU\n", per_cu); grid = -1; (void)hipGetLastError(); return; }
        grid = cus;
    }
    if (grid < 0) return;
    (void)hipMemsetAsync((char*)d_ws + WS_CTL, 0, CTL_ZERO_BYTES, stream);
    Args a{};
    for (int i = 0; i < 24; ++i) a.in[i] = (const float*)d_in[i];
    a.out = (float*)d_out; a.ws = (unsigned char*)d_ws;
#if MK_ONE_LAUNCH
    a.ph_lo = 0; a.ph_hi = N_PHASES;
    void* kargs[] = {&a};
    hipError_t e = hipLaunchCooperativeKernel((const void*)mk_fwd, dim3(grid), dim3(NTHREADS), kargs, LDS_BYTES, stream);
    if (e != hipSuccess) fprintf(stderr, "kernel_launch: cooperative launch failed: %s\n", hipGetErrorString(e));
    if (PROBE_PHASE >= 0) { a.ph_lo = PROBE_PHASE; a.ph_hi = PROBE_PHASE + 1; hipLaunchKernelGGL(mk_fwd, dim3(grid), dim3(NTHREADS), LDS_BYTES, stream, a); }
#else
    for (int p = 0; p < N_PHASES; ++p) { a.ph_lo = p; a.ph_hi = p + 1; hipLaunchKernelGGL(mk_fwd, dim3(grid), dim3(NTHREADS), LDS_BYTES, stream, a); }
#endif
}
```

Before: 2.442 ms.

## Fuse norms into GEMM epilogues, merge prep/norm phase, retune barriers and HGRN MFMA

The post-norm residual and the next pre-norm are folded into the output-projection and down-projection GEMMs. They use an after-drain epilogue that reduces row sums of squares across the eight column tiles through global partial buffers and per-row-block counters. This removes two grid-wide phases and barriers per layer, and the first norm is merged into the prep phase behind a GEMV completion counter. Several unrelated tweaks ride along: a wider group size for tile swizzling, barrier fences swapped for buffer_inv, non-temporal stores in deferred transposes, rotated mixer branch order per block, 16x16x32 MFMAs in HGRN, and a vectorized state store. The new per-tile spin-waits assume all eight column tiles of a row block are co-resident, which risks stalls or deadlock.

```diff
diff --git a/kernel.hip b/kernel.hip
--- a/kernel.hip
+++ b/kernel.hip
@@ -15,7 +15,7 @@
 typedef short bf16x8 __attribute__((ext_vector_type(8)));
 typedef float f32x4 __attribute__((ext_vector_type(4)));
 typedef unsigned u32x4 __attribute__((ext_vector_type(4)));
-constexpr int BM = 256, BK = 64, HALF = 128, HTB = HALF * BK * 2, STAGE_BYTES = 8 * HTB, NXCD = 8, WGM = 4;
+constexpr int BM = 256, BK = 64, HALF = 128, HTB = HALF * BK * 2, STAGE_BYTES = 8 * HTB, NXCD = 8, WGM = 8;
 
 __host__ __device__ __forceinline__ int lds_byte(int r, int c) { const int st = (r >> 4) * 2 + (c >> 5), rr = r & 15, cc = c & 31, ob = rr * 64 + cc * 2; return st * 1024 + (ob ^ (((ob >> 9) & 1) << 5)); }
 __host__ __device__ __forceinline__ void stage_rc(int b, int& R, int& C) { const int st = b / 1024, sb = b % 1024, swz = sb ^ (((sb >> 9) & 1) << 5); R = (st >> 1) * 16 + swz / 64; C = (st & 1) * 32 + (swz % 64) / 2; }
@@ -55,7 +55,7 @@
 __device__ __forceinline__ float sigmoidf_fast(float x) { return __builtin_amdgcn_rcpf(1.0f + __expf(-x)); }
 
 struct EpiF32 {
-    static constexpr bool PERM = false, KEEP_ACC = false;
+    static constexpr bool PERM = false, KEEP_ACC = false, AFTER_DRAIN = false;
     float* C; int ldc;
     __device__ __forceinline__ void operator()(const f32x4 (&acc)[2][2][4][2], const Unit& u, int wr, int wc, int fr, int fq) const {
         const int row0 = u.pm * BM + wr * 64 + fr, col0 = u.pn * BM + wc * 32 + 4 * fq;
@@ -70,7 +70,7 @@
     }
 };
 struct EpiBf16 {
-    static constexpr bool PERM = true, KEEP_ACC = false;
+    static constexpr bool PERM = true, KEEP_ACC = false, AFTER_DRAIN = false;
     bf16_t* O; int ldc;
     __device__ __forceinline__ void operator()(const f32x4 (&acc)[2][2][4][2], const Unit& u, int wr, int wc, int fr, int fq) const {
         const int row0 = u.pm * BM + wr * 64 + fr, col0 = u.pn * BM + wc * 32 + 8 * fq;
@@ -85,7 +85,7 @@
     }
 };
 struct EpiInGate {
-    static constexpr bool PERM = true, KEEP_ACC = false;
+    static constexpr bool PERM = true, KEEP_ACC = false, AFTER_DRAIN = false;
     bf16_t* INP; bf16_t* GATES; const float* bgate;
     __device__ __forceinline__ void operator()(const f32x4 (&acc)[2][2][4][2], const Unit& u, int wr, int wc, int fr, int fq) const {
         const int row0 = u.pm * BM + wr * 64 + fr; const bool gate = u.pn >= 31;
@@ -129,7 +129,7 @@
     }
 };
 struct EpiRelu2 {
-    static constexpr bool PERM = true, KEEP_ACC = false;
+    static constexpr bool PERM = true, KEEP_ACC = false, AFTER_DRAIN = false;
     bf16_t* O; int ldc;
     __device__ __forceinline__ void operator()(const f32x4 (&acc)[2][2][4][2], const Unit& u, int wr, int wc, int fr, int fq) const {
         const int row0 = u.pm * BM + wr * 64 + fr, col0 = u.pn * BM + wc * 32 + 8 * fq;
@@ -146,7 +146,7 @@
     }
 };
 struct EpiMerge {
-    static constexpr bool PERM = true, KEEP_ACC = true;
+    static constexpr bool PERM = true, KEEP_ACC = true, AFTER_DRAIN = false;
     bf16_t* MERGED; const bf16_t* GATES;
     __device__ __forceinline__ void operator()(f32x4 (&acc)[2][2][4][2], const Unit& u, int wr, int wc, int fr, int fq) const {
         const int row0 = u.pm * BM + wr * 64 + fr, col0 = u.pn * BM + wc * 32 + 8 * fq; const int seg = u.seg;
@@ -169,6 +169,86 @@
                         u32x4 w; w.x = cvt_pk_bf16(a0[0] * bf_lo(g.x), a0[1] * bf_hi(g.x)); w.y = cvt_pk_bf16(a0[2] * bf_lo(g.y), a0[3] * bf_hi(g.y));
                         w.z = cvt_pk_bf16(a1[0] * bf_lo(g.z), a1[1] * bf_hi(g.z)); w.w = cvt_pk_bf16(a1[2] * bf_lo(g.w), a1[3] * bf_hi(g.w));
                         *(u32x4*)(MERGED + row * 2048 + col0 + bj * HALF) = w; } } }
+    }
+};
+
+struct EpiNormFused {
+    static constexpr bool PERM = false, KEEP_ACC = false, AFTER_DRAIN = true;
+    const float* xin; float* xout; bf16_t* H;
+    const float* g; const float* wpost; const float* wpre; const float* sc; const float* sh;
+    float* xs1; float* xs2; unsigned* cnt1; unsigned* cnt2;
+    __device__ __forceinline__ void operator()(const f32x4 (&)[2][2][4][2], const Unit&, int, int, int, int) const {}
+    __device__ __forceinline__ void row_rstd(const f32x4 (&v)[2][2][4][2], const Unit& u, int wr, int wc, int fr, int fq, PG8_LAS float* P, PG8_LAS float* S, float* xs, unsigned* cnt, int tid) const {
+#pragma unroll
+        for (int ai = 0; ai < 2; ++ai)
+#pragma unroll
+            for (int m = 0; m < 4; ++m) { float s = 0.f;
+#pragma unroll
+                for (int bj = 0; bj < 2; ++bj)
+#pragma unroll
+                    for (int n = 0; n < 2; ++n) { const f32x4 x = v[ai][bj][m][n]; s += (x[0] * x[0] + x[1] * x[1]) + (x[2] * x[2] + x[3] * x[3]); }
+                s += __shfl_xor(s, 16); s += __shfl_xor(s, 32);
+                if (fq == 0) P[(ai * HALF + wr * 64 + m * 16 + fr) * 4 + wc] = s; }
+        __syncthreads();
+        if (tid < 256) { const float t = (P[tid * 4] + P[tid * 4 + 1]) + (P[tid * 4 + 2] + P[tid * 4 + 3]);
+            __hip_atomic_store(xs + (size_t)(u.pm * BM + tid) * 8 + u.pn, t, __ATOMIC_RELAXED, __HIP_MEMORY_SCOPE_AGENT); }
+        asm volatile("s_waitcnt vmcnt(0)" ::: "memory");
+        __syncthreads();
+        if (tid == 0) { __hip_atomic_fetch_add(cnt + 64 * u.pm, 1u, __ATOMIC_RELAXED, __HIP_MEMORY_SCOPE_AGENT);
+            unsigned sp = 0;
+            while (__hip_atomic_load(cnt + 64 * u.pm, __ATOMIC_RELAXED, __HIP_MEMORY_SCOPE_AGENT) < 8u) { __builtin_amdgcn_s_sleep(1); if (++sp > (1u << 22)) break; } }
+        __syncthreads();
+        if (tid < 256) { const float* q = xs + (size_t)(u.pm * BM + tid) * 8; float t = 0.f;
+#pragma unroll
+            for (int j = 0; j < 8; ++j) t += __hip_atomic_load(q + j, __ATOMIC_RELAXED, __HIP_MEMORY_SCOPE_AGENT);
+            S[tid] = __builtin_amdgcn_rsqf(t * (1.0f / 2048.f) + 1e-6f); }
+        __syncthreads();
+    }
+    __device__ __forceinline__ void fused(f32x4 (&acc)[2][2][4][2], const Unit& u, int wr, int wc, int fr, int fq, PG8_LAS unsigned char* lds, int tid) const {
+        PG8_LAS float* P = (PG8_LAS float*)lds; PG8_LAS float* S = (PG8_LAS float*)(lds + 4096);
+        const int b = u.pm >> 3, col0 = u.pn * BM + wc * 32 + 4 * fq, row0 = u.pm * BM + wr * 64 + fr;
+        row_rstd(acc, u, wr, wc, fr, fq, P, S, xs1, cnt1, tid);
+        {
+            f32x4 gw[2][2];
+#pragma unroll
+            for (int bj = 0; bj < 2; ++bj)
+#pragma unroll
+                for (int n = 0; n < 2; ++n) gw[bj][n] = *(const f32x4*)(g + (size_t)b * 12288 + col0 + bj * HALF + n * 16) * *(const f32x4*)(wpost + col0 + bj * HALF + n * 16);
+#pragma unroll
+            for (int ai = 0; ai < 2; ++ai)
+#pragma unroll
+                for (int m = 0; m < 4; ++m) { const int r = ai * HALF + wr * 64 + m * 16 + fr; const float rs = S[r]; const size_t off = (size_t)(u.pm * BM + r) * 2048 + col0;
+                    f32x4 xv[2][2];
+#pragma unroll
+                    for (int bj = 0; bj < 2; ++bj)
+#pragma unroll
+                        for (int n = 0; n < 2; ++n) xv[bj][n] = *(const f32x4*)(xin + off + bj * HALF + n * 16);
+#pragma unroll
+                    for (int bj = 0; bj < 2; ++bj)
+#pragma unroll
+                        for (int n = 0; n < 2; ++n) { const f32x4 xn = xv[bj][n] + gw[bj][n] * (acc[ai][bj][m][n] * rs); acc[ai][bj][m][n] = xn; *(f32x4*)(xout + off + bj * HALF + n * 16) = xn; }
+                    asm volatile("" ::: "memory"); }
+        }
+        if (wpre == nullptr) return;
+        row_rstd(acc, u, wr, wc, fr, fq, P, S, xs2, cnt2, tid);
+        {
+            f32x4 a[2][2], c[2][2];
+#pragma unroll
+            for (int bj = 0; bj < 2; ++bj)
+#pragma unroll
+                for (int n = 0; n < 2; ++n) { const int cc = col0 + bj * HALF + n * 16;
+                    a[bj][n] = *(const f32x4*)(wpre + cc) * (*(const f32x4*)(sc + (size_t)b * 12288 + cc) + 1.0f); c[bj][n] = *(const f32x4*)(sh + (size_t)b * 12288 + cc); }
+#pragma unroll
+            for (int ai = 0; ai < 2; ++ai)
+#pragma unroll
+                for (int m = 0; m < 4; ++m) { const int r = ai * HALF + wr * 64 + m * 16 + fr; const float rs = S[r]; bf16_t* hp = H + (size_t)(u.pm * BM + r) * 2048 + col0;
+#pragma unroll
+                    for (int bj = 0; bj < 2; ++bj)
+#pragma unroll
+                        for (int n = 0; n < 2; ++n) { const f32x4 h = (acc[ai][bj][m][n] * rs) * a[bj][n] + c[bj][n];
+                            unsigned long long w = (unsigned long long)cvt_pk_bf16(h[0], h[1]) | ((unsigned long long)cvt_pk_bf16(h[2], h[3]) << 32);
+                            *(unsigned long long*)(hp + bj * HALF + n * 16) = w; } }
+        }
     }
 };
 
@@ -234,7 +314,7 @@
             PG8_WAIT_V(8); PG8_WAIT_L(0); PG8_BAR; PG8_MMA(1, 0, At, B0); PG8_MMA(1, 1, At, B1); PG8_BAR; PG8_SCHED;
         }
         if constexpr (ALIGN_EPI) { if (wr == 0) PG8_BAR; }
-        E(acc, cur, wr, wc, fr, fq);
+        if constexpr (!Epi::AFTER_DRAIN) E(acc, cur, wr, wc, fr, fq);
         if (!has_next) break;
         if (!(Epi::KEEP_ACC && nxt.seg != 0)) {
 #pragma unroll
@@ -252,6 +332,7 @@
     PG8_WAIT_V(0);
     if constexpr (!ALIGN_EPI) { if (wr == 0) PG8_BAR; }
     PG8_BAR;
+    if constexpr (Epi::AFTER_DRAIN) E.fused(acc, cur, wr, wc, fr, fq, lds, tid);
 #undef PG8_SA
 #undef PG8_SB
 #undef PG8_STAGE
@@ -273,7 +354,7 @@
 constexpr float EPS = 1e-6f;
 
 constexpr size_t MiB = 1u << 20;
-constexpr size_t WS_CTL = 0, CTL_ZERO_BYTES = 1 * MiB;
+constexpr size_t WS_CTL = 0, CTL_ZERO_BYTES = 128 * 1024;
 constexpr size_t WS_MOD = 1 * MiB;
 constexpr size_t WS_LB = WS_MOD + 512 * 1024;
 constexpr size_t WS_BIAS = WS_LB + 16 * 1024;
@@ -291,7 +372,10 @@
 constexpr size_t WS_ATTL = 676 * MiB;
 constexpr size_t WS_HDEC = 676 * MiB + 512 * 1024;
 constexpr size_t WS_HSTATE = WS_MPART;
-constexpr size_t WS_END = 677 * MiB;
+constexpr size_t WS_XS = 677 * MiB;
+constexpr size_t WS_CNT = 32 * 1024;
+constexpr int GEMV_CNT_WORD = 8 * 2048;
+constexpr size_t WS_END = 680 * MiB;
 
 constexpr int G1_GEMM_CUS = 220;
 constexpr int LDS_BYTES = 147456;
@@ -362,14 +446,13 @@
             asm volatile("s_waitcnt vmcnt(0)" ::: "memory");
             const unsigned og = xb_add(&bar[XB_TOP], 1u);
             const unsigned tg = og / nx;
-            if (og + 1u == (tg + 1u) * nx) xb_add(&bar[XB_TOPGEN], 1u);
-            else XB_SPIN(xb_ld(&bar[XB_TOPGEN]) == tg, bar);
-            __builtin_amdgcn_fence(__ATOMIC_ACQUIRE, "agent");
+            asm volatile("buffer_inv sc1" ::: "memory");
+            if (og + 1u != (tg + 1u) * nx) XB_SPIN(xb_ld(&bar[XB_TOP]) < (tg + 1u) * nx, bar);
             xb_add(&bar[XB_XGEN(b.x)], 1u);
             asm volatile("s_waitcnt vmcnt(0)" ::: "memory");
         } else {
+            asm volatile("buffer_inv sc1" ::: "memory");
             XB_SPIN(xb_ld(&bar[XB_XGEN(b.x)]) == gen, bar);
-            __builtin_amdgcn_fence(__ATOMIC_ACQUIRE, "agent");
             asm volatile("s_waitcnt vmcnt(0)" ::: "memory");
         }
     }
@@ -408,7 +491,7 @@
 #pragma unroll
     for (int i = 0; i < 16; ++i) v[i] = __builtin_nontemporal_load((const GAS f32x4*)(src + (size_t)i * t.N));
 }
-__device__ __forceinline__ void tr_finish(const TrItem& t, const f32x4 (&v)[16], LAS unsigned char* scr, int lane) {
+template <bool NTS> __device__ __forceinline__ void tr_finish(const TrItem& t, const f32x4 (&v)[16], LAS unsigned char* scr, int lane) {
     const int q = lane >> 4, p = lane & 15;
 #pragma unroll
     for (int c = 0; c < 4; ++c) {
@@ -421,13 +504,17 @@
 #pragma unroll
     for (int j = 0; j < 8; ++j) { const int n = (lane >> 3) + 8 * j, ch = lane & 7;
         const v4u o = *(const LAS v4u*)(scr + n * 144 + ch * 16);
-        *(GAS v4u*)(t.dst + (size_t)n * t.ldt + 8 * ch) = o; }
+        if (NTS) __builtin_nontemporal_store(o, (GAS v4u*)(t.dst + (size_t)n * t.ldt + 8 * ch)); else *(GAS v4u*)(t.dst + (size_t)n * t.ldt + 8 * ch) = o; }
     LDS_WAIT(); asm volatile("" ::: "memory");
 }
 
 constexpr int TR_IN = 32 * 124, TR_GATE = 32 * 96, TR_A = 16 * 32, TR_B = 4 * 32, TR_C = 12 * 32, TR_O = 32 * 32, TR_UP = 32 * 128, TR_DOWN = 128 * 32;
 constexpr int TR_PER_LAYER = TR_IN + TR_GATE + TR_A + TR_B + TR_C + TR_O + TR_UP + TR_DOWN, TR_FIRST = TR_IN + TR_GATE;
-constexpr int PREP_ITEMS = (G1_GEMM_CUS < 256) ? TR_FIRST : 2 * TR_PER_LAYER;
+#ifndef TR_EXTRA_IN_PREP
+#define TR_EXTRA_IN_PREP (TR_A + TR_B + TR_C + TR_O)
+#endif
+constexpr int TR_SPLIT = TR_FIRST + TR_EXTRA_IN_PREP;
+constexpr int PREP_ITEMS = (G1_GEMM_CUS < 256) ? TR_SPLIT : 2 * TR_PER_LAYER;
 __device__ __forceinline__ TrItem tr_decode(Frame& F, int it) {
     const Args& A = *F.a;
     const int l = it / TR_PER_LAYER; int r = it % TR_PER_LAYER;
@@ -448,14 +535,14 @@
         drow = OFF_CA + 256 * (ch >> 7) + 128 * isg + (ch & 127); }
     TrItem t; t.src = W + (size_t)(64 * kb) * N + 64 * nb; t.dst = WT + (size_t)drow * ldt + col_off + 64 * kb; t.N = N; t.ldt = ldt; return t;
 }
-__device__ __forceinline__ void transposes(Frame& F, int gw, int ngw, int lo_item, int hi_item) {
+template <bool NTS = false> __device__ __forceinline__ void transposes(Frame& F, int gw, int ngw, int lo_item, int hi_item) {
     LAS unsigned char* scr = F.lds + F.wave * 16384;
     for (int it = lo_item + gw; it < hi_item; it += 2 * ngw) {
         const bool two = (it + ngw) < hi_item;
         const TrItem t0 = tr_decode(F, it), t1 = tr_decode(F, two ? it + ngw : it);
         f32x4 v0[16], v1[16];
         tr_load(t0, v0, F.lane); if (two) tr_load(t1, v1, F.lane);
-        tr_finish(t0, v0, scr, F.lane); if (two) tr_finish(t1, v1, scr, F.lane);
+        tr_finish<NTS>(t0, v0, scr, F.lane); if (two) tr_finish<NTS>(t1, v1, scr, F.lane);
     }
 }
 
@@ -494,14 +581,17 @@
         __syncthreads();
         if (F.tid < 128) { const int b = F.tid >> 5, col = F.tid & 31, cc4 = col >> 2, j = col & 3; float sacc = 0.f;
             for (int q = 0; q < 64; ++q) sacc += red[(q * 8 + cc4) * 16 + b * 4 + j];
-            MOD[((size_t)l * 4 + b) * 12288 + cg * 32 + col] = sacc + A.in[IN_BADA][l * 12288 + cg * 32 + col]; }
-        __syncthreads();
+            __hip_atomic_store(&MOD[((size_t)l * 4 + b) * 12288 + cg * 32 + col], sacc + A.in[IN_BADA][l * 12288 + cg * 32 + col], __ATOMIC_RELAXED, __HIP_MEMORY_SCOPE_AGENT); }
+        asm volatile("s_waitcnt vmcnt(0)" ::: "memory");
+        __syncthreads();
+        if (F.tid == 0) __hip_atomic_fetch_add((unsigned*)(F.ws + WS_CNT) + GEMV_CNT_WORD, 1u, __ATOMIC_RELAXED, __HIP_MEMORY_SCOPE_AGENT);
     }
 }
 #ifndef GEMV_FIRST_ITEMS
 #define GEMV_FIRST_ITEMS 768
 #endif
 constexpr int GEMV_FIRST = GEMV_FIRST_ITEMS, GEMV_ALL = 768;
+__device__ __forceinline__ void norm_phase(Frame& F, const float* xin, float* xout, const bf16* y, const float* g, const float* wpost, const float* wpre, const float* sc, const float* sh, bf16* H);
 __device__ __forceinline__ void prep_phase(Frame& F) {
     const Args& A = *F.a;
     float* LB = (float*)(F.ws + WS_LB); float* BT = (float*)(F.ws + WS_BIAS);
@@ -520,6 +610,14 @@
     }
     __syncthreads();
     transposes(F, F.bid * NWAVES + F.wave, F.G * NWAVES, 0, PREP_ITEMS);
+    __syncthreads();
+    if (F.tid == 0) { const unsigned want = (G1_GEMM_CUS < 256) ? (unsigned)GEMV_FIRST : (unsigned)GEMV_ALL; unsigned sp = 0;
+        while (__hip_atomic_load((unsigned*)(F.ws + WS_CNT) + GEMV_CNT_WORD, __ATOMIC_RELAXED, __HIP_MEMORY_SCOPE_AGENT) < want) { __builtin_amdgcn_s_sleep(1); if (++sp > (1u << 22)) break; }
+        __builtin_amdgcn_fence(__ATOMIC_ACQUIRE, "agent");
+        asm volatile("s_waitcnt vmcnt(0)" ::: "memory"); }
+    __syncthreads();
+    { const float* MOD = (const float*)(F.ws + WS_MOD);
+      norm_phase(F, A.in[IN_X], nullptr, nullptr, nullptr, nullptr, A.in[IN_NPRE], MOD + 1 * 2048, MOD + 0 * 2048, (bf16*)(F.ws + WS_H)); }
 }
 
 __device__ __forceinline__ void norm_phase(Frame& F, const float* xin, float* xout, const bf16* y, const float* g  , const float* wpost,
@@ -757,35 +855,36 @@
     LAS float* DEC = (LAS float*)(F.lds + HG_DEC); LAS float* OB = (LAS float*)(F.lds + HG_O);
     const int w = F.wave, li = F.lane & 15, g4 = F.lane >> 4;
     const int pk = F.tid & 127, pi = F.tid >> 7;
-    for (int it = F.bid; it < 256; it += F.G) {
-        const int bh = it >> 3, grp = it & 7, b = bh >> 3, h = bh & 7;
+    for (int it0 = F.bid; it0 < 256; it0 += F.G) {
+        const int grp = OUT ? (it0 >> 3) & 7 : it0 & 7, bh = OUT ? (it0 & 7) | ((it0 >> 6) << 3) : it0 >> 3, it = bh * 8 + grp, b = bh >> 3, h = bh & 7;
         pg8::f32x4 R[8];
 #pragma unroll
         for (int kb = 0; kb < 8; ++kb) R[kb] = (pg8::f32x4){0.f, 0.f, 0.f, 0.f};
         if (OUT && grp > 0) {
-            const float* hs = HS + (size_t)(bh * 8) * 16384 + (size_t)(4 * g4) * 128 + 16 * w + li; const float* dj = HD + (size_t)(bh * 8) * 128 + 4 * g4;
-            float nx[8][4]; f32x4 nd[8];
-#pragma unroll
-            for (int kb = 0; kb < 8; ++kb) { nd[kb] = *(const GAS f32x4*)(dj + 16 * kb);
-#pragma unroll
-                for (int rg = 0; rg < 4; ++rg) nx[kb][rg] = hs[(16 * kb + rg) * 128]; }
+            LAS float* PL = OB;
+            __syncthreads();
+            if (F.tid < 128) {
+                float d[7];
+#pragma unroll
+                for (int j = 0; j < 7; ++j) d[j] = HD[(size_t)(bh * 8 + (j < grp ? j : 0)) * 128 + F.tid];
+                float p = 1.f;
+#pragma unroll
+                for (int j = 8; j >= 0; --j) { const bool on = j < grp; PL[j * 128 + F.tid] = on ? p : 0.f; if (on) p *= d[j < 7 ? j : 0]; }
+            }
+            __syncthreads();
+            const float* hb = HS + (size_t)(bh * 8) * 16384 + F.tid * 4;
+            f32x4 x0[8], x1[8], x2[8];
+#define HG_LOADJ(x, j) { const int jj = (j) < grp ? (j) : grp - 1; const float* p_ = hb + (size_t)jj * 16384; _Pragma("unroll") for (int kb = 0; kb < 8; ++kb) x[kb] = *(const GAS f32x4*)(p_ + kb * 2048); }
+#define HG_CONS(x, j) { _Pragma("unroll") for (int kb = 0; kb < 8; ++kb) { const f32x4 pv = *(const LAS f32x4*)(PL + (j) * 128 + 16 * kb + 4 * g4); R[kb] = R[kb] + pv * x[kb]; } }
+            HG_LOADJ(x0, 0) HG_LOADJ(x1, 1) HG_LOADJ(x2, 2)
 #pragma unroll 1
-            for (int j = 0; j < grp; ++j) {
-                float cx[8][4]; f32x4 cd[8];
-#pragma unroll
-                for (int kb = 0; kb < 8; ++kb) { cd[kb] = nd[kb];
-#pragma unroll
-                    for (int rg = 0; rg < 4; ++rg) cx[kb][rg] = nx[kb][rg]; }
-                if (j + 1 < grp) { hs += 16384; dj += 128;
-#pragma unroll
-                    for (int kb = 0; kb < 8; ++kb) { nd[kb] = *(const GAS f32x4*)(dj + 16 * kb);
-#pragma unroll
-                        for (int rg = 0; rg < 4; ++rg) nx[kb][rg] = hs[(16 * kb + rg) * 128]; } }
-#pragma unroll
-                for (int kb = 0; kb < 8; ++kb)
-#pragma unroll
-                    for (int rg = 0; rg < 4; ++rg) R[kb][rg] = cd[kb][rg] * R[kb][rg] + cx[kb][rg];
+            for (int j = 0; j < grp; j += 3) {
+                HG_CONS(x0, j) HG_LOADJ(x0, j + 3)
+                HG_CONS(x1, j + 1) HG_LOADJ(x1, j + 4)
+                HG_CONS(x2, j + 2) HG_LOADJ(x2, j + 5)
             }
+#undef HG_LOADJ
+#undef HG_CONS
         }
         float decp = 1.0f;
         const float lbk = LB[h * 128 + pk];
@@ -837,18 +936,21 @@
             for (int i = 0; i < 4; ++i) {
                 const s16x4 vf = lds_tr16(VS + (16 * i + 4 * g4 + (li >> 2)) * 288 + (16 * w + 4 * (li & 3)) * 2);
                 if (OUT) {
-                    pg8::f32x4 ad = (pg8::f32x4){0.f, 0.f, 0.f, 0.f}; s16x4 qf[8];
-#pragma unroll
-                    for (int kb = 0; kb < 8; ++kb) { const s16x4 kf = *(const LAS s16x4*)(KINV + (16 * i + li) * 272 + (16 * kb + 4 * g4) * 2);
-                        qf[kb] = *(const LAS s16x4*)(QD + (16 * i + li) * 272 + (16 * kb + 4 * g4) * 2);
-                        ad = __builtin_amdgcn_mfma_f32_16x16x16bf16_1k(kf, qf[kb], ad, 0, 0, 0); }
+                    pg8::f32x4 ad = (pg8::f32x4){0.f, 0.f, 0.f, 0.f}; s16x4 qf[8], kf[8];
+#pragma unroll
+                    for (int kb = 0; kb < 8; ++kb) { kf[kb] = *(const LAS s16x4*)(KINV + (16 * i + li) * 272 + (16 * kb + 4 * g4) * 2);
+                        qf[kb] = *(const LAS s16x4*)(QD + (16 * i + li) * 272 + (16 * kb + 4 * g4) * 2); }
+                    __builtin_amdgcn_sched_barrier(0);
+#pragma unroll
+                    for (int kp = 0; kp < 4; ++kp) ad = __builtin_amdgcn_mfma_f32_16x16x32_bf16(__builtin_shufflevector(kf[2 * kp], kf[2 * kp + 1], 0, 1, 2, 3, 4, 5, 6, 7), __builtin_shufflevector(qf[2 * kp], qf[2 * kp + 1], 0, 1, 2, 3, 4, 5, 6, 7), ad, 0, 0, 0);
 #pragma unroll
                     for (int rg = 0; rg < 4; ++rg) if (4 * g4 + rg > li) ad[rg] = 0.f;
                     const s16x4 adf = pack4(ad[0], ad[1], ad[2], ad[3]);
-                    pg8::f32x4 oT = __builtin_amdgcn_mfma_f32_16x16x16bf16_1k(vf, adf, (pg8::f32x4){0.f, 0.f, 0.f, 0.f}, 0, 0, 0);
-#pragma unroll
-                    for (int kb = 0; kb < 8; ++kb) { const s16x4 rf = pack4(R[kb][0], R[kb][1], R[kb][2], R[kb][3]);
-                        oT = __builtin_amdgcn_mfma_f32_16x16x16bf16_1k(rf, qf[kb], oT, 0, 0, 0); }
+                    const s16x4 z4 = (s16x4){0, 0, 0, 0};
+                    pg8::f32x4 oT = __builtin_amdgcn_mfma_f32_16x16x32_bf16(__builtin_shufflevector(vf, z4, 0, 1, 2, 3, 4, 5, 6, 7), __builtin_shufflevector(adf, z4, 0, 1, 2, 3, 4, 5, 6, 7), (pg8::f32x4){0.f, 0.f, 0.f, 0.f}, 0, 0, 0);
+#pragma unroll
+                    for (int kp = 0; kp < 4; ++kp) { const s16x4 r0 = pack4(R[2 * kp][0], R[2 * kp][1], R[2 * kp][2], R[2 * kp][3]), r1 = pack4(R[2 * kp + 1][0], R[2 * kp + 1][1], R[2 * kp + 1][2], R[2 * kp + 1][3]);
+                        oT = __builtin_amdgcn_mfma_f32_16x16x32_bf16(__builtin_shufflevector(r0, r1, 0, 1, 2, 3, 4, 5, 6, 7), __builtin_shufflevector(qf[2 * kp], qf[2 * kp + 1], 0, 1, 2, 3, 4, 5, 6, 7), oT, 0, 0, 0); }
                     *(LAS pg8::f32x4*)(OB + (16 * i + li) * 132 + 16 * w + 4 * g4) = oT;
                 }
 #pragma unroll
@@ -868,21 +970,19 @@
             }
         }
         if (!OUT) {
-            float* hs = HS + (size_t)it * 16384 + (size_t)(4 * g4) * 128 + 16 * w + li;
-#pragma unroll
-            for (int kb = 0; kb < 8; ++kb)
-#pragma unroll
-                for (int rg = 0; rg < 4; ++rg) hs[(16 * kb + rg) * 128] = R[kb][rg];
+            float* hs = HS + (size_t)it * 16384 + F.tid * 4;
+#pragma unroll
+            for (int kb = 0; kb < 8; ++kb) *(GAS pg8::f32x4*)(hs + kb * 2048) = R[kb];
             if (F.tid < 128) HD[(size_t)it * 128 + F.tid] = decp;
         }
     }
 }
 
-constexpr int N_PHASES = 2 + 9 * DEPTH;
+constexpr int N_PHASES = 1 + 7 * DEPTH;
 #define IN(p) (lo <= (p) && (p) < hi)
 #define SEAM(p) do { if ((p) + 1 < hi) xcd_barrier(bar); } while (0)
 template <int L> __device__ __forceinline__ void layer_phases(Frame& F, const Args& args, const int lo, const int hi, const XcdBarrier& bar) {
-    constexpr int P0 = 2 + 9 * L;
+    constexpr int P0 = 1 + 7 * L;
     if (IN(P0 + 0)) {
         unsigned char* wl = F.ws + WS_W + (size_t)L * W_LAYER;
         const int NG = (L == 0 && F.G > G1_GEMM_CUS) ? G1_GEMM_CUS : F.G;
@@ -890,11 +990,14 @@
             pg8::Gemm g{(const bf16*)(F.ws + WS_H), (const bf16*)(wl + WO_CAT1), DM, DM}; pg8::StaticOrder S; S.init(M, N1, DM, NG, F.bid);
             pg8::EpiInGate E{(bf16*)(F.ws + WS_INP), (bf16*)(F.ws + WS_GATES), args.in[IN_BGATE] + L * NGATE};
             pg8::gemm_phase<pg8::EpiInGate, pg8::StaticOrder>(F.lds + RING_OFF, g, S, E);
-        } else if (L == 0) { if (GEMV_FIRST < GEMV_ALL) gemv_items(F, GEMV_FIRST, GEMV_ALL, F.bid - NG, F.G - NG); transposes(F, (F.bid - NG) * NWAVES + F.wave, (F.G - NG) * NWAVES, TR_FIRST, 2 * TR_PER_LAYER); }
+        } else if (L == 0) { if (GEMV_FIRST < GEMV_ALL) gemv_items(F, GEMV_FIRST, GEMV_ALL, F.bid - NG, F.G - NG); transposes<true>(F, (F.bid - NG) * NWAVES + F.wave, (F.G - NG) * NWAVES, TR_SPLIT, 2 * TR_PER_LAYER); }
         SEAM(P0 + 0);
     }
     if (IN(P0 + 1)) {
-        hgrn_group_phase<false>(F, L, nullptr); __syncthreads(); attn_phase(F); __syncthreads(); conv_phase(F, L, (bf16*)(F.ws + WS_YCAT));
+        const int rot = F.bid % 3;
+        if (rot == 0) { hgrn_group_phase<false>(F, L, nullptr); __syncthreads(); attn_phase(F); __syncthreads(); conv_phase(F, L, (bf16*)(F.ws + WS_YCAT)); }
+        else if (rot == 1) { attn_phase(F); __syncthreads(); conv_phase(F, L, (bf16*)(F.ws + WS_YCAT)); __syncthreads(); hgrn_group_phase<false>(F, L, nullptr); }
+        else { conv_phase(F, L, (bf16*)(F.ws + WS_YCAT)); __syncthreads(); hgrn_group_phase<false>(F, L, nullptr); __syncthreads(); attn_phase(F); }
         SEAM(P0 + 1);
     }
     if (IN(P0 + 2)) {
@@ -910,36 +1013,32 @@
     }
     if (IN(P0 + 4)) {
         unsigned char* wl = F.ws + WS_W + (size_t)L * W_LAYER;
+        const float* modl = (const float*)(F.ws + WS_MOD) + (size_t)L * 4 * 12288;
         pg8::Gemm g{(const bf16*)(F.ws + WS_MERGED), (const bf16*)(wl + WO_O), DM, DM}; pg8::StaticOrder S; S.init(M, DM, DM, F.G, F.bid);
-        pg8::EpiBf16 E{(bf16*)(F.ws + WS_Y), DM};
-        pg8::gemm_phase<pg8::EpiBf16, pg8::StaticOrder>(F.lds + RING_OFF, g, S, E);
+        float* XS = (float*)(F.ws + WS_XS) + (size_t)(L * 2 + 0) * 2 * 65536; unsigned* CN = (unsigned*)(F.ws + WS_CNT) + (L * 2 + 0) * 2 * 2048;
+        pg8::EpiNormFused E{L == 0 ? args.in[IN_X] : args.out, args.out, (bf16*)(F.ws + WS_H), modl + 2 * 2048, args.in[IN_NPOST] + L * DM, args.in[IN_MPRE] + L * DM, modl + 4 * 2048, modl + 3 * 2048,
+                            XS, XS + 65536, CN, CN + 2048};
+        pg8::gemm_phase<pg8::EpiNormFused, pg8::StaticOrder>(F.lds + RING_OFF, g, S, E);
         SEAM(P0 + 4);
     }
     if (IN(P0 + 5)) {
-        const float* modl = (const float*)(F.ws + WS_MOD) + (size_t)L * 4 * 12288;
-        norm_phase(F, L == 0 ? args.in[IN_X] : args.out, args.out, (const bf16*)(F.ws + WS_Y), modl + 2 * 2048, args.in[IN_NPOST] + L * DM, args.in[IN_MPRE] + L * DM, modl + 4 * 2048, modl + 3 * 2048, (bf16*)(F.ws + WS_H));
-        SEAM(P0 + 5);
-    }
-    if (IN(P0 + 6)) {
         unsigned char* wl = F.ws + WS_W + (size_t)L * W_LAYER;
         pg8::Gemm g{(const bf16*)(F.ws + WS_H), (const bf16*)(wl + WO_UP), DM, DM}; pg8::StaticOrder S; S.init(M, DFF, DM, F.G, F.bid);
         pg8::EpiRelu2 E{(bf16*)(F.ws + WS_U), DFF};
         pg8::gemm_phase<pg8::EpiRelu2, pg8::StaticOrder>(F.lds + RING_OFF, g, S, E);
-        SEAM(P0 + 6);
-    }
-    if (IN(P0 + 7)) {
+        SEAM(P0 + 5);
+    }
+    if (IN(P0 + 6)) {
         unsigned char* wl = F.ws + WS_W + (size_t)L * W_LAYER;
-        pg8::Gemm g{(const bf16*)(F.ws + WS_U), (const bf16*)(wl + WO_DOWN), DFF, DFF}; pg8::StaticOrder S; S.init(M, DM, DFF, F.G, F.bid);
-        pg8::EpiBf16 E{(bf16*)(F.ws + WS_Y), DM};
-        pg8::gemm_phase<pg8::EpiBf16, pg8::StaticOrder>(F.lds + RING_OFF, g, S, E);
-        SEAM(P0 + 7);
-    }
-    if (IN(P0 + 8)) {
         const float* modl = (const float*)(F.ws + WS_MOD) + (size_t)L * 4 * 12288;
         const float* modn = (const float*)(F.ws + WS_MOD) + (size_t)(L + 1) * 4 * 12288;
         constexpr bool lastl = (L == DEPTH - 1);
-        norm_phase(F, args.out, args.out, (const bf16*)(F.ws + WS_Y), modl + 5 * 2048, args.in[IN_MPOST] + L * DM, lastl ? nullptr : args.in[IN_NPRE] + (lastl ? 0 : (L + 1)) * DM, modn + 1 * 2048, modn + 0 * 2048, (bf16*)(F.ws + WS_H));
-        SEAM(P0 + 8);
+        pg8::Gemm g{(const bf16*)(F.ws + WS_U), (const bf16*)(wl + WO_DOWN), DFF, DFF}; pg8::StaticOrder S; S.init(M, DM, DFF, F.G, F.bid);
+        float* XS = (float*)(F.ws + WS_XS) + (size_t)(L * 2 + 1) * 2 * 65536; unsigned* CN = (unsigned*)(F.ws + WS_CNT) + (L * 2 + 1) * 2 * 2048;
+        pg8::EpiNormFused E{args.out, args.out, (bf16*)(F.ws + WS_H), modl + 5 * 2048, args.in[IN_MPOST] + L * DM, lastl ? nullptr : args.in[IN_NPRE] + (lastl ? 0 : (L + 1)) * DM, modn + 1 * 2048, modn + 0 * 2048,
+                            XS, XS + 65536, CN, CN + 2048};
+        pg8::gemm_phase<pg8::EpiNormFused, pg8::StaticOrder>(F.lds + RING_OFF, g, S, E);
+        SEAM(P0 + 6);
     }
 }
 __global__ void __launch_bounds__(NTHREADS, 2) mk_fwd(Args args) {
@@ -954,8 +1053,6 @@
     XcdBarrier bar; bar.bar = (unsigned*)(F.ws + WS_CTL) + 4096; bar.x = 0; bar.st = nullptr;
     if (hi - lo > 1) bar = xcd_barrier_post((unsigned*)(F.ws + WS_CTL) + 4096, MISC + 8);
     if (IN(0)) { prep_phase(F); SEAM(0); }
-    if (IN(1)) { const float* MOD = (const float*)(F.ws + WS_MOD);
-        norm_phase(F, args.in[IN_X], nullptr, nullptr, nullptr, nullptr, args.in[IN_NPRE], MOD + 1 * 2048, MOD + 0 * 2048, (bf16*)(F.ws + WS_H)); SEAM(1); }
     layer_phases<0>(F, args, lo, hi, bar);
     layer_phases<1>(F, args, lo, hi, bar);
 }
```

Measured after the change: 2.316 ms (median of 3 runs). 1.05x faster.
